# Performance work log

Measured on AMD Instinct MI355X. Metric: run time of the kernel, lower is better.

## Reference

```python
"""One inference step (1 trunk layer) of a hybrid causal decoder with Hymba-style parallel head groups.

Layer: x -> x + W_out[ concat( dilated sliding-window attention (3 dilation groups, denominator-weighted),
                               short gated conv mixer ) ]( RMSNorm(x) )
        -> + squared-ReLU MLP( RMSNorm(.) ) ; final RMSNorm.  No positional encoding (NoPE).

Inputs:
  x_prompt        (BATCH, SEQ, D_MODEL)          positions 0..SEQ-1
  x_sample        (DEC_BATCH, DEC_SEQ, D_MODEL)  positions PAST_LEN..PAST_LEN+DEC_SEQ-1
  cache_kv_w128   (DEPTH, DEC_BATCH, min(128, PAST_LEN), 2, HEADS_PER_GROUP, HEAD_DIM)   last rows of K/V (group w=128,d=1)
  cache_kv_w512   (DEPTH, DEC_BATCH, min(512, PAST_LEN), 2, HEADS_PER_GROUP, HEAD_DIM)   (group w=512,d=4)
  cache_kv_w2048  (DEPTH, DEC_BATCH, min(2048, PAST_LEN), 2, HEADS_PER_GROUP, HEAD_DIM)  (group w=2048,d=16)
  state_conv      (DEPTH, DEC_BATCH, CONV_K-1, CONV_CH)  last (width-1) conv input rows (C * h)
  weights: norm_attn_g (DEPTH,D), w_in (DEPTH,D,IN_WIDTH), conv_w (DEPTH,CONV_K,CONV_CH), w_out (DEPTH,MIX_WIDTH,D),
           norm_mlp_g (DEPTH,D), w_up (DEPTH,D,D_FF), w_down (DEPTH,D_FF,D), norm_final_g (D,)

Output tuple:
  (y_prompt        (BATCH, SEQ, D_MODEL),
   y_sample        (DEC_BATCH, DEC_SEQ, D_MODEL),
   new_kv_w128_p   (DEPTH, BATCH, min(128, SEQ), 2, H, HD),
   new_kv_w512_p   (DEPTH, BATCH, min(512, SEQ), 2, H, HD),
   new_kv_w2048_p  (DEPTH, BATCH, min(2048, SEQ), 2, H, HD),
   new_conv_p      (DEPTH, BATCH, CONV_K-1, CONV_CH),
   new_kv_w128_s   (DEPTH, DEC_BATCH, min(128, PAST_LEN+DEC_SEQ), 2, H, HD),
   new_kv_w512_s   (DEPTH, DEC_BATCH, min(512, PAST_LEN+DEC_SEQ), 2, H, HD),
   new_kv_w2048_s  (DEPTH, DEC_BATCH, min(2048, PAST_LEN+DEC_SEQ), 2, H, HD),
   new_conv_s      (DEPTH, DEC_BATCH, CONV_K-1, CONV_CH))
"""
import jax, jax.numpy as jnp
from jax import lax

D_MODEL = 1024
BATCH = 8
SEQ = 8192
DEPTH = 1
DEC_BATCH = 128
DEC_SEQ = 8
PAST_LEN = 8192

WINDOWS = (128, 512, 2048)
DILATIONS = (1, 4, 16)
N_GROUPS = 3
HEADS_PER_GROUP = 4
HEAD_DIM = D_MODEL // 16
GROUP_WIDTH = HEADS_PER_GROUP * HEAD_DIM
ATTN_WIDTH = N_GROUPS * GROUP_WIDTH
CONV_CH = D_MODEL - ATTN_WIDTH
MIX_WIDTH = ATTN_WIDTH + CONV_CH
CONV_K = 3
IN_WIDTH = 3 * ATTN_WIDTH + 3 * CONV_CH
SPLITS = (ATTN_WIDTH, 2 * ATTN_WIDTH, 3 * ATTN_WIDTH,
          3 * ATTN_WIDTH + CONV_CH, 3 * ATTN_WIDTH + 2 * CONV_CH)
D_FF = 4 * D_MODEL
QBLOCK = 128
EPS = 1e-6


def rmsnorm(x, g):
    xf = x.astype(jnp.float32)
    y = xf * lax.rsqrt(jnp.mean(xf * xf, axis=-1, keepdims=True) + EPS)
    return (y * g.astype(jnp.float32)).astype(x.dtype)


def dilated_group_attn(q, k_ctx, v_ctx, q_idx, dilation, n_keys):
    """q: [B,T,H,HD]; k_ctx,v_ctx: [B,N,H,HD]; q_idx: [T] context index of each query.
    Each query reads context rows at distances 0, d, 2d, ..., n_keys-1 times d (gathered by stride).
    Returns output [B,T,H,HD] and log softmax denominator [B,T,H]."""
    idx = q_idx[:, None] - dilation * jnp.arange(n_keys, dtype=jnp.int32)[None, :]
    valid = idx >= 0
    idx = jnp.maximum(idx, 0)
    k_g = jnp.take(k_ctx, idx, axis=1)
    v_g = jnp.take(v_ctx, idx, axis=1)
    s = jnp.einsum("bthd,btkhd->bhtk", q, k_g).astype(jnp.float32) * (HEAD_DIM ** -0.5)
    s = jnp.where(valid[None, None], s, -jnp.inf)
    lse = jax.nn.logsumexp(s, axis=-1)
    p = jnp.exp(s - lse[..., None])
    o = jnp.einsum("bhtk,btkhd->bthd", p.astype(v_ctx.dtype), v_g)
    return o, jnp.transpose(lse, (0, 2, 1))


def attend_groups(q, k_ctxs, v_ctxs, q_idxs):
    """q: [B,T,G,H,HD]. Runs the three (window, dilation) groups and weights each head slot's
    group outputs by their softmax denominators (softmax over groups of log-denominators)."""
    b, t = q.shape[0], q.shape[1]
    outs, lses = [], []
    for g in range(N_GROUPS):
        o, lse = dilated_group_attn(q[:, :, g], k_ctxs[g], v_ctxs[g], q_idxs[g],
                                    DILATIONS[g], WINDOWS[g] // DILATIONS[g] + 1)
        outs.append(o)
        lses.append(lse)
    o = jnp.stack(outs, axis=2)
    lse = jnp.stack(lses, axis=2)
    alpha = jax.nn.softmax(lse, axis=2)
    return (o * alpha[..., None].astype(o.dtype)).reshape(b, t, ATTN_WIDTH)


def mixing_sublayer(xn, kv_pasts, conv_past, w_in, conv_w, w_out, blocked):
    """Parallel head groups: one combined input projection, attention groups + gated conv, one output projection."""
    b, t, _ = xn.shape
    proj = jnp.einsum("btd,de->bte", xn, w_in)
    q, k, v, gate_b, gate_c, h = jnp.split(proj, SPLITS, axis=-1)
    q = q.reshape(b, t, N_GROUPS, HEADS_PER_GROUP, HEAD_DIM)
    k = k.reshape(b, t, N_GROUPS, HEADS_PER_GROUP, HEAD_DIM)
    v = v.reshape(b, t, N_GROUPS, HEADS_PER_GROUP, HEAD_DIM)

    k_ctxs, v_ctxs, q_idxs, new_kv = [], [], [], []
    for g in range(N_GROUPS):
        kv_new = jnp.stack([k[:, :, g], v[:, :, g]], axis=2)
        if kv_pasts is None:
            ctx = kv_new
            base = 0
        else:
            ctx = jnp.concatenate([kv_pasts[g], kv_new], axis=1)
            base = kv_pasts[g].shape[1]
        n_ctx = ctx.shape[1]
        k_ctxs.append(ctx[:, :, 0])
        v_ctxs.append(ctx[:, :, 1])
        q_idxs.append(base + jnp.arange(t, dtype=jnp.int32))
        new_kv.append(ctx[:, n_ctx - min(WINDOWS[g], n_ctx):])

    if blocked:
        def block_fn(start):
            qb = lax.dynamic_slice_in_dim(q, start, QBLOCK, axis=1)
            idx = start + jnp.arange(QBLOCK, dtype=jnp.int32)
            return attend_groups(qb, k_ctxs, v_ctxs, [idx] * N_GROUPS)
        starts = jnp.arange(t // QBLOCK, dtype=jnp.int32) * QBLOCK
        attn = lax.map(block_fn, starts)
        attn = jnp.transpose(attn, (1, 0, 2, 3)).reshape(b, t, ATTN_WIDTH)
    else:
        attn = attend_groups(q, k_ctxs, v_ctxs, q_idxs)

    u = gate_c * h
    past = jnp.zeros((b, CONV_K - 1, CONV_CH), u.dtype) if conv_past is None else conv_past
    cctx = jnp.concatenate([past, u], axis=1)
    y = conv_w[0] * cctx[:, 0:t]
    for j in range(1, CONV_K):
        y = y + conv_w[j] * cctx[:, j:j + t]
    conv_out = gate_b * y
    new_conv = cctx[:, cctx.shape[1] - (CONV_K - 1):]

    mixed = jnp.concatenate([attn, conv_out], axis=-1)
    return jnp.einsum("bte,ed->btd", mixed, w_out), new_kv, new_conv


def squared_relu_mlp(x, w_up, w_down):
    hdn = jnp.square(jax.nn.relu(jnp.einsum("btd,df->btf", x, w_up)))
    return jnp.einsum("btf,fd->btd", hdn, w_down)


def run_trunk(x, kv_caches, conv_state, norm_attn_g, w_in, conv_w, w_out,
              norm_mlp_g, w_up, w_down, norm_final_g, blocked):
    new_kv = [[], [], []]
    new_conv = []
    for l in range(DEPTH):
        kv_pasts = None if kv_caches is None else [c[l] for c in kv_caches]
        cpast = None if conv_state is None else conv_state[l]
        mix, kv_l, conv_l = mixing_sublayer(rmsnorm(x, norm_attn_g[l]), kv_pasts, cpast,
                                            w_in[l], conv_w[l], w_out[l], blocked)
        x = x + mix
        x = x + squared_relu_mlp(rmsnorm(x, norm_mlp_g[l]), w_up[l], w_down[l])
        for g in range(N_GROUPS):
            new_kv[g].append(kv_l[g])
        new_conv.append(conv_l)
    y = rmsnorm(x, norm_final_g)
    return (y, jnp.stack(new_kv[0]), jnp.stack(new_kv[1]), jnp.stack(new_kv[2]), jnp.stack(new_conv))


def setup_inputs(seed: int = 0) -> dict:
    key = jax.random.key(seed)
    ks = jax.random.split(key, 16)
    f32 = jnp.float32
    lens = [min(w, PAST_LEN) for w in WINDOWS]
    return {
        "x_prompt": jax.random.normal(ks[0], (BATCH, SEQ, D_MODEL), f32),
        "x_sample": jax.random.normal(ks[1], (DEC_BATCH, DEC_SEQ, D_MODEL), f32),
        "cache_kv_w128": jax.random.normal(ks[2], (DEPTH, DEC_BATCH, lens[0], 2, HEADS_PER_GROUP, HEAD_DIM), f32),
        "cache_kv_w512": jax.random.normal(ks[3], (DEPTH, DEC_BATCH, lens[1], 2, HEADS_PER_GROUP, HEAD_DIM), f32),
        "cache_kv_w2048": jax.random.normal(ks[4], (DEPTH, DEC_BATCH, lens[2], 2, HEADS_PER_GROUP, HEAD_DIM), f32),
        "state_conv": 0.5 * jax.random.normal(ks[5], (DEPTH, DEC_BATCH, CONV_K - 1, CONV_CH), f32),
        "norm_attn_g": 1.0 + 0.02 * jax.random.normal(ks[6], (DEPTH, D_MODEL), f32),
        "w_in": jax.random.normal(ks[7], (DEPTH, D_MODEL, IN_WIDTH), f32) * D_MODEL ** -0.5,
        "conv_w": jax.random.normal(ks[8], (DEPTH, CONV_K, CONV_CH), f32) * CONV_K ** -0.5,
        "w_out": jax.random.normal(ks[9], (DEPTH, MIX_WIDTH, D_MODEL), f32) * MIX_WIDTH ** -0.5,
        "norm_mlp_g": 1.0 + 0.02 * jax.random.normal(ks[10], (DEPTH, D_MODEL), f32),
        "w_up": jax.random.normal(ks[11], (DEPTH, D_MODEL, D_FF), f32) * D_MODEL ** -0.5,
        "w_down": jax.random.normal(ks[12], (DEPTH, D_FF, D_MODEL), f32) * D_FF ** -0.5,
        "norm_final_g": 1.0 + 0.02 * jax.random.normal(ks[13], (D_MODEL,), f32),
    }


def reference(x_prompt, x_sample, cache_kv_w128, cache_kv_w512, cache_kv_w2048, state_conv,
              norm_attn_g, w_in, conv_w, w_out, norm_mlp_g, w_up, w_down, norm_final_g):
    y_prompt, kv128_p, kv512_p, kv2048_p, conv_p = run_trunk(
        x_prompt, None, None, norm_attn_g, w_in, conv_w, w_out,
        norm_mlp_g, w_up, w_down, norm_final_g, True)
    y_sample, kv128_s, kv512_s, kv2048_s, conv_s = run_trunk(
        x_sample, [cache_kv_w128, cache_kv_w512, cache_kv_w2048], state_conv,
        norm_attn_g, w_in, conv_w, w_out, norm_mlp_g, w_up, w_down, norm_final_g, False)
    return (y_prompt, y_sample, kv128_p, kv512_p, kv2048_p, conv_p,
            kv128_s, kv512_s, kv2048_s, conv_s)
```

## Files before the change

### kernel.hip

```cpp
#include <hip/hip_runtime.h>
#include <cstdio>
#include <cstdint>
#include <hip/hip_cooperative_groups.h>
namespace cg = cooperative_groups;
namespace pg8 {
#define PG8_LAS __attribute__((address_space(3)))
typedef unsigned short bf16_t;
typedef short bf16x8 __attribute__((ext_vector_type(8)));
typedef float f32x4 __attribute__((ext_vector_type(4)));
typedef unsigned u32x4 __attribute__((ext_vector_type(4)));
constexpr int BM = 256, BK = 64, HALF = 128, HTB = HALF * BK * 2  , STAGE_BYTES = 8 * HTB, NXCD = 8, WGM = 8;

__host__ __device__ __forceinline__ int lds_byte(int r, int c) { const int st = (r >> 4) * 2 + (c >> 5), rr = r & 15, cc = c & 31, ob = rr * 64 + cc * 2; return st * 1024 + (ob ^ (((ob >> 9) & 1) << 5)); }
__host__ __device__ __forceinline__ void stage_rc(int b, int& R, int& C) { const int st = b / 1024, sb = b % 1024, swz = sb ^ (((sb >> 9) & 1) << 5); R = (st >> 1) * 16 + swz / 64; C = (st & 1) * 32 + (swz % 64) / 2; }
__host__ __device__ __forceinline__ int perm32(int rho) { const int n = rho >> 4, i = rho & 15; return 8 * (i >> 2) + 4 * n + (i & 3); }

struct Unit { int pm, pn, lin; };
struct Gemm { const bf16_t* A; const bf16_t* Bt; int M, N, K; };

struct StaticOrder {
    int nM, nN, nwg, G, c;
    __host__ __device__ void init(int M, int N, int G_, int c_) { nM = M / BM; nN = N / BM; nwg = nM * nN; G = G_; c = c_; }
    __host__ __device__ bool next(int i, Unit& u) const {
        const long L = (long)i * G + c; if (L >= nwg) return false;
        int wgid = (int)L; { const int q = nwg / NXCD, r = nwg % NXCD, xcd = wgid % NXCD, off = wgid / NXCD; wgid = (xcd < r ? xcd * (q + 1) : r * (q + 1) + (xcd - r) * q) + off; }
        const int nig = WGM * nN, gid = wgid / nig, fm = gid * WGM, gsz = (nM - fm) < WGM ? (nM - fm) : WGM;
        u.pm = fm + ((wgid % nig) % gsz); u.pn = (wgid % nig) / gsz; u.lin = (int)L; return true;
    }
    __device__ __forceinline__ void a_ready(const Unit&) const {}
    __device__ __forceinline__ void done(const Unit&) const {}
};

__device__ __forceinline__ unsigned cvt_pk_bf16(float lo, float hi) { unsigned r; asm volatile("v_cvt_pk_bf16_f32 %0, %1, %2" : "=v"(r) : "v"(lo), "v"(hi)); return r; }
typedef float f32x2 __attribute__((ext_vector_type(2)));
constexpr int NCP = 6, CP_CHUNK = 512 * NCP;
constexpr int CP_C0 = 128 * 5, CP_C1 = 128 * 21, CP_C2 = 128 * 85, CP_NCHUNK = CP_C0 + CP_C1 + CP_C2;
struct CopyJob { const float *s0, *s1, *s2; float *d0, *d1, *d2; int base; };
__device__ __forceinline__ void cp_chunk(const CopyJob& cj, int chunk, const float*& sp, float*& dp, int& so, int& dof) {
    chunk = chunk >= CP_NCHUNK ? CP_NCHUNK - 1 : chunk;
    if (chunk < CP_C0) { const int b = chunk / 5, k = (chunk - b * 5) * CP_CHUNK; sp = cj.s0; dp = cj.d0; so = ((b * 128 + 8) * 128 + k) * 16; dof = (b * 128 * 128 + k) * 16; }
    else if (chunk < CP_C0 + CP_C1) { const int i = chunk - CP_C0, b = i / 21, k = (i - b * 21) * CP_CHUNK; sp = cj.s1; dp = cj.d1; so = ((b * 512 + 8) * 128 + k) * 16; dof = (b * 512 * 128 + k) * 16; }
    else { const int i = chunk - CP_C0 - CP_C1, b = i / 85, k = (i - b * 85) * CP_CHUNK; sp = cj.s2; dp = cj.d2; so = ((b * 2048 + 8) * 128 + k) * 16; dof = (b * 2048 * 128 + k) * 16; }
}
template <int MODE> struct EpiScaleBf16 {
    static constexpr bool PERM = true, AFTER_DRAIN = false;
    bf16_t* O; int ldc; const float* rs; float eps; CopyJob cj;
    __device__ __forceinline__ void operator()(const f32x4 (&acc)[2][2][4][2], const Unit& u, int wr, int wc, int fr, int fq) const {
        const int row0 = u.pm * BM + wr * 64 + fr; const int col0 = u.pn * BM + wc * 32 + 8 * fq;
        float sc[8];
        if (MODE == 0) {
#pragma unroll
            for (int i = 0; i < 8; ++i) sc[i] = rs[row0 + (i >> 2) * HALF + (i & 3) * 16];
        } else {
            f32x4 pv[8];
#pragma unroll
            for (int i = 0; i < 8; ++i) pv[i] = *(const f32x4*)(rs + (size_t)(row0 + (i >> 2) * HALF + (i & 3) * 16) * 16 + 4 * fq);
#pragma unroll
            for (int i = 0; i < 8; ++i) { float ss = (pv[i][0] + pv[i][1]) + (pv[i][2] + pv[i][3]); ss += __shfl_xor(ss, 16); ss += __shfl_xor(ss, 32);
                sc[i] = __builtin_amdgcn_rsqf(ss * (1.0f / 1024.0f) + eps); }
        }
        u32x4 cpa[NCP], cpb[NCP]; const float *spa, *spb; float *dpa, *dpb; int soa, sob, doa, dob;
        { const int ch = __builtin_amdgcn_readfirstlane(2 * (cj.base + u.lin)); cp_chunk(cj, ch, spa, dpa, soa, doa); cp_chunk(cj, ch + 1, spb, dpb, sob, dob); }
        const int toff = threadIdx.x * 16;
        { const __amdgpu_buffer_rsrc_t ra = __builtin_amdgcn_make_buffer_rsrc((void*)spa, 0, 0x7fffffff, 0x00020000), rb = __builtin_amdgcn_make_buffer_rsrc((void*)spb, 0, 0x7fffffff, 0x00020000);
#pragma unroll
          for (int j = 0; j < NCP; ++j) cpa[j] = __builtin_amdgcn_raw_buffer_load_b128(ra, toff, soa + j * 8192, 0);
#pragma unroll
          for (int j = 0; j < NCP; ++j) cpb[j] = __builtin_amdgcn_raw_buffer_load_b128(rb, toff, sob + j * 8192, 0); }
        asm volatile("" ::: "memory");
#pragma unroll
        for (int ai = 0; ai < 2; ++ai)
#pragma unroll
            for (int m = 0; m < 4; ++m) { const int row = row0 + ai * HALF + m * 16; const float s1 = sc[ai * 4 + m];
                bf16_t* rowp = O + (size_t)row * ldc + col0;
#pragma unroll
                for (int bj = 0; bj < 2; ++bj) { f32x4 v0 = acc[ai][bj][m][0] * s1, v1 = acc[ai][bj][m][1] * s1;
                    if (MODE == 1) {
#pragma unroll
                        for (int e = 0; e < 4; ++e) { const float x0 = fmaxf(v0[e], 0.f), x1 = fmaxf(v1[e], 0.f); v0[e] = x0 * x0; v1[e] = x1 * x1; } }
                    u32x4 w; w.x = cvt_pk_bf16(v0[0], v0[1]); w.y = cvt_pk_bf16(v0[2], v0[3]); w.z = cvt_pk_bf16(v1[0], v1[1]); w.w = cvt_pk_bf16(v1[2], v1[3]);
                    *(u32x4*)(rowp + bj * HALF) = w; } }
        asm volatile("" ::: "memory");
        { const __amdgpu_buffer_rsrc_t ra = __builtin_amdgcn_make_buffer_rsrc((void*)dpa, 0, 0x7fffffff, 0x00020000), rb = __builtin_amdgcn_make_buffer_rsrc((void*)dpb, 0, 0x7fffffff, 0x00020000);
#pragma unroll
          for (int j = 0; j < NCP; ++j) __builtin_amdgcn_raw_buffer_store_b128(cpa[j], ra, toff, doa + j * 8192, 0);
#pragma unroll
          for (int j = 0; j < NCP; ++j) __builtin_amdgcn_raw_buffer_store_b128(cpb[j], rb, toff, dob + j * 8192, 0); }
    }
};
template <bool WB> struct EpiRes {
    static constexpr bool PERM = false, AFTER_DRAIN = false;
    const float* base0; const float* base1; int split_row; float* out; bf16_t* xb; float* stats;
    __device__ __forceinline__ void operator()(const f32x4 (&acc)[2][2][4][2], const Unit& u, int wr, int wc, int fr, int fq) const {
        typedef unsigned u32x2v __attribute__((ext_vector_type(2)));
        const int col0 = u.pn * BM + wc * 32 + 4 * fq; const int rt0 = u.pm * BM;
        const float* base = rt0 < split_row ? base0 : base1; const int rsub = rt0 < split_row ? 0 : split_row;
#pragma unroll
        for (int ai = 0; ai < 2; ++ai)
#pragma unroll
            for (int m = 0; m < 4; ++m) { const int r = rt0 + ai * HALF + wr * 64 + m * 16 + fr; const size_t off = (size_t)r * 1024 + col0, offb = (size_t)(r - rsub) * 1024 + col0; float ss = 0.f;
#pragma unroll
                for (int bj = 0; bj < 2; ++bj)
#pragma unroll
                    for (int n = 0; n < 2; ++n) { const f32x4 bs = *(const f32x4*)(base + offb + bj * HALF + n * 16); const f32x4 o = bs + acc[ai][bj][m][n];
                        *(f32x4*)(out + off + bj * HALF + n * 16) = o;
                        if (WB) { u32x2v w; w.x = cvt_pk_bf16(o[0], o[1]); w.y = cvt_pk_bf16(o[2], o[3]); *(u32x2v*)(xb + off + bj * HALF + n * 16) = w; }
                        ss += (o[0] * o[0] + o[1] * o[1]) + (o[2] * o[2] + o[3] * o[3]); }
                ss += __shfl_xor(ss, 16); ss += __shfl_xor(ss, 32);
                if (fq == 0) stats[(size_t)r * 16 + u.pn * 4 + wc] = ss;
                if (m & 1) asm volatile("" ::: "memory"); }
    }
};

template <class Epi, class Sched, bool ALIGN_EPI = false, bool SP2 = false>
__device__ __forceinline__ void gemm_phase(PG8_LAS unsigned char* lds, const Gemm g, const Sched& S, const Epi& E) {
    const int tid = threadIdx.x, wid = __builtin_amdgcn_readfirstlane(tid >> 6), lane = tid & 63, wr = wid >> 2, wc = wid & 3, fr = lane & 15, fq = lane >> 4;
    const int K = g.K, nt = K / BK;
    unsigned voffA[2], voffB[2];
#pragma unroll
    for (int i = 0; i < 2; ++i) { int R, C; stage_rc(tid * 16 + i * 8192, R, C); const int Rb = Epi::PERM ? ((R & ~31) + perm32(R & 31)) : R;
        voffA[i] = (unsigned)(R * K + C) * 2u; voffB[i] = (unsigned)(Rb * K + C) * 2u; }
    const size_t kstep = (size_t)(BK * 2);
    const size_t hstep = (size_t)HALF * K * 2;
    const size_t tstep = 2 * hstep;
    const unsigned ldsw = (unsigned)wid * 1024u;
    const int aoff = lds_byte(wr * 64 + fr, fq * 8), boff = lds_byte(wc * 32 + fr, fq * 8);
#define PG8_SA(b, h) (((b) * 2 + (h)) * HTB)
#define PG8_SB(b, h) ((4 + (b) * 2 + (h)) * HTB)
#define PG8_STAGE(bufoff, gbase, voff) do { _Pragma("unroll") for (int _i = 0; _i < 2; ++_i) \
        __builtin_amdgcn_global_load_lds((const unsigned*)((const char*)(gbase) + (voff)[_i]), (PG8_LAS unsigned*)(lds + (bufoff) + ldsw + _i * 8192), 16, 0, 0); } while (0)
#define PG8_LDA(dst, b, h) do { _Pragma("unroll") for (int m = 0; m < 4; ++m) _Pragma("unroll") for (int k = 0; k < 2; ++k) dst[m][k] = *(const PG8_LAS bf16x8*)(lds + PG8_SA(b, h) + aoff + m * 2048 + k * 1024); } while (0)
#define PG8_LDB(dst, b, h) do { _Pragma("unroll") for (int n = 0; n < 2; ++n) _Pragma("unroll") for (int k = 0; k < 2; ++k) dst[n][k] = *(const PG8_LAS bf16x8*)(lds + PG8_SB(b, h) + boff + n * 2048 + k * 1024); } while (0)
#define PG8_MMA(ai, bj, At, Bt) do { __builtin_amdgcn_s_setprio(1); _Pragma("unroll") for (int m = 0; m < 4; ++m) _Pragma("unroll") for (int n = 0; n < 2; ++n) _Pragma("unroll") for (int k = 0; k < 2; ++k) \
        acc[ai][bj][m][n] = __builtin_amdgcn_mfma_f32_16x16x32_bf16(Bt[n][k], At[m][k], acc[ai][bj][m][n], 0, 0, 0); __builtin_amdgcn_s_setprio(0); } while (0)
#define PG8_WAIT_V(n) asm volatile("s_waitcnt vmcnt(" #n ")" ::: "memory")
#define PG8_WAIT_L(n) asm volatile("s_waitcnt lgkmcnt(" #n ")" ::: "memory")
#define PG8_BAR __builtin_amdgcn_s_barrier()
#define PG8_SCHED __builtin_amdgcn_sched_barrier(0)
    Unit cur, nxt; int ui = 0;
    if (!S.next(0, cur)) return;
    f32x4 acc[2][2][4][2];
#pragma unroll
    for (int a = 0; a < 2; ++a)
#pragma unroll
        for (int b = 0; b < 2; ++b)
#pragma unroll
            for (int m = 0; m < 4; ++m)
#pragma unroll
                for (int n = 0; n < 2; ++n) acc[a][b][m][n] = (f32x4){0.f, 0.f, 0.f, 0.f};
    bf16x8 At[4][2], B0[2][2], B1[2][2];
    const char* cA = (const char*)g.A + (size_t)cur.pm * tstep; const char* cB = (const char*)g.Bt + (size_t)cur.pn * tstep;
    S.a_ready(cur);
    if constexpr (SP2) {
        PG8_STAGE(PG8_SB(0, 0), cB, voffB); PG8_STAGE(PG8_SB(0, 1), cB + hstep, voffB); PG8_STAGE(PG8_SA(0, 0), cA, voffA); PG8_STAGE(PG8_SA(0, 1), cA + hstep, voffA);
        if (wr == 1) PG8_BAR;
        PG8_WAIT_V(2); PG8_BAR;
        PG8_STAGE(PG8_SB(1, 0), cB + kstep, voffB); PG8_STAGE(PG8_SA(1, 0), cA + kstep, voffA); PG8_STAGE(PG8_SB(1, 1), cB + hstep + kstep, voffB);
        PG8_WAIT_V(6); PG8_BAR;
    } else {
        PG8_STAGE(PG8_SB(0, 0), cB, voffB); PG8_STAGE(PG8_SA(0, 0), cA, voffA); PG8_STAGE(PG8_SB(0, 1), cB + hstep, voffB); PG8_STAGE(PG8_SA(0, 1), cA + hstep, voffA);
        if (wr == 1) PG8_BAR;
        PG8_WAIT_V(4); PG8_BAR;
        PG8_STAGE(PG8_SB(1, 0), cB + kstep, voffB); PG8_STAGE(PG8_SA(1, 0), cA + kstep, voffA); PG8_STAGE(PG8_SB(1, 1), cB + hstep + kstep, voffB);
        PG8_WAIT_V(6); PG8_BAR;
    }
    for (;;) {
        const bool has_next = S.next(ui + 1, nxt);
        const char* nA = has_next ? (const char*)g.A + (size_t)nxt.pm * tstep : cA; const char* nB = has_next ? (const char*)g.Bt + (size_t)nxt.pn * tstep : cB;
        for (int t = 0; t < nt; t += 2) {
            const bool last = (t == nt - 2);
            const char* a1 = cA + (size_t)(t + 1) * kstep;
            const char* a2 = last ? nA : cA + (size_t)(t + 2) * kstep; const char* b2 = last ? nB : cB + (size_t)(t + 2) * kstep;
            const char* a3 = a2 + kstep; const char* b3 = b2 + kstep;
            if (last && has_next) S.a_ready(nxt);
            if constexpr (SP2) {
            PG8_LDB(B0, 0, 0); PG8_LDB(B1, 0, 1); PG8_SCHED; PG8_LDA(At, 0, 0); PG8_STAGE(PG8_SA(1, 1), a1 + hstep, voffA);
            PG8_WAIT_V(8); PG8_WAIT_L(0); PG8_BAR; PG8_MMA(0, 0, At, B0); PG8_MMA(0, 1, At, B1); PG8_BAR; PG8_SCHED;
            PG8_LDA(At, 0, 1); PG8_STAGE(PG8_SB(0, 0), b2, voffB); PG8_STAGE(PG8_SB(0, 1), b2 + hstep, voffB); PG8_STAGE(PG8_SA(0, 0), a2, voffA);
            PG8_WAIT_V(8); PG8_WAIT_L(0); PG8_BAR; PG8_MMA(1, 0, At, B0); PG8_MMA(1, 1, At, B1); PG8_BAR; PG8_SCHED;
            PG8_LDB(B0, 1, 0); PG8_LDB(B1, 1, 1); PG8_SCHED; PG8_LDA(At, 1, 0); PG8_STAGE(PG8_SA(0, 1), a2 + hstep, voffA);
            PG8_WAIT_V(8); PG8_WAIT_L(0); PG8_BAR; PG8_MMA(0, 0, At, B0); PG8_MMA(0, 1, At, B1); PG8_BAR; PG8_SCHED;
            PG8_LDA(At, 1, 1); PG8_STAGE(PG8_SB(1, 0), b3, voffB); PG8_STAGE(PG8_SB(1, 1), b3 + hstep, voffB); PG8_STAGE(PG8_SA(1, 0), a3, voffA);
            PG8_WAIT_V(8); PG8_WAIT_L(0); PG8_BAR; PG8_MMA(1, 0, At, B0); PG8_MMA(1, 1, At, B1); PG8_BAR; PG8_SCHED;
            } else {
            PG8_LDB(B0, 0, 0); PG8_SCHED; PG8_LDA(At, 0, 0); PG8_STAGE(PG8_SA(1, 1), a1 + hstep, voffA);
            PG8_WAIT_L(8); PG8_BAR; PG8_WAIT_L(0); PG8_MMA(0, 0, At, B0); PG8_BAR; PG8_SCHED;
            PG8_LDB(B1, 0, 1); PG8_STAGE(PG8_SB(0, 0), b2, voffB);
            PG8_BAR; PG8_WAIT_L(0); PG8_MMA(0, 1, At, B1); PG8_BAR;
            PG8_LDA(At, 0, 1); PG8_STAGE(PG8_SA(0, 0), a2, voffA);
            PG8_BAR; PG8_WAIT_L(0); PG8_MMA(1, 0, At, B0); PG8_BAR; PG8_SCHED;
            PG8_STAGE(PG8_SB(0, 1), b2 + hstep, voffB);
            PG8_WAIT_V(6); PG8_BAR; PG8_MMA(1, 1, At, B1); PG8_BAR;
            PG8_LDB(B0, 1, 0); PG8_SCHED; PG8_LDA(At, 1, 0); PG8_STAGE(PG8_SA(0, 1), a2 + hstep, voffA);
            PG8_WAIT_L(8); PG8_BAR; PG8_WAIT_L(0); PG8_MMA(0, 0, At, B0); PG8_BAR; PG8_SCHED;
            PG8_LDB(B1, 1, 1); PG8_STAGE(PG8_SB(1, 0), b3, voffB);
            PG8_BAR; PG8_WAIT_L(0); PG8_MMA(0, 1, At, B1); PG8_BAR;
            PG8_LDA(At, 1, 1); PG8_STAGE(PG8_SA(1, 0), a3, voffA);
            PG8_BAR; PG8_WAIT_L(0); PG8_MMA(1, 0, At, B0); PG8_BAR; PG8_SCHED;
            PG8_STAGE(PG8_SB(1, 1), b3 + hstep, voffB);
            PG8_WAIT_V(6); PG8_BAR; PG8_MMA(1, 1, At, B1); PG8_BAR;
            }
        }
        if constexpr (ALIGN_EPI) { if (wr == 0) PG8_BAR; }
        if constexpr (!Epi::AFTER_DRAIN) { E(acc, cur, wr, wc, fr, fq); S.done(cur); }
        if (!has_next) break;
#pragma unroll
        for (int a = 0; a < 2; ++a)
#pragma unroll
            for (int b = 0; b < 2; ++b)
#pragma unroll
                for (int m = 0; m < 4; ++m)
#pragma unroll
                    for (int n = 0; n < 2; ++n) acc[a][b][m][n] = (f32x4){0.f, 0.f, 0.f, 0.f};
        cur = nxt; cA = nA; cB = nB; ++ui;
        if constexpr (ALIGN_EPI) { if (wr == 1) PG8_BAR; }
    }
    PG8_WAIT_V(0);
    if constexpr (!ALIGN_EPI) { if (wr == 0) PG8_BAR; }
    PG8_BAR;
    if constexpr (Epi::AFTER_DRAIN) { E.fused(acc, cur, wr, wc, fr, fq, lds, wid, lane); S.done(cur); }
#undef PG8_SA
#undef PG8_SB
#undef PG8_STAGE
#undef PG8_LDA
#undef PG8_LDB
#undef PG8_MMA
#undef PG8_WAIT_V
#undef PG8_WAIT_L
#undef PG8_BAR
#undef PG8_SCHED
}
}
#ifndef PG8_SP2
#define PG8_SP2 true
#endif
#ifndef PG8_ALIGN
#define PG8_ALIGN true
#endif
#ifndef PROBE_REP
#define PROBE_REP -1
#endif
#ifndef REP_A
#define REP_A 1
#endif
#ifndef REP_B
#define REP_B 1
#endif
#ifndef REP_C
#define REP_C 1
#endif
#ifndef PROBE_P2MASK
#define PROBE_P2MASK 0
#endif
#ifndef MK_N_LAUNCHES
#define MK_N_LAUNCHES 1
#endif

constexpr int D = 1024, FF = 4096, NIN = 3072;
constexpr int MP = 8 * 8192, MS = 128 * 8, M = MP + MS;
constexpr int TP = 8192;
constexpr float EPS = 1e-6f;
constexpr int NWAVES = 8;
#define GAS __attribute__((address_space(1)))
#define LAS __attribute__((address_space(3)))
typedef unsigned short bf16;
typedef unsigned v4u __attribute__((ext_vector_type(4)));
typedef unsigned v2u __attribute__((ext_vector_type(2)));
typedef float f32x4 __attribute__((ext_vector_type(4)));
typedef short bf16x8 __attribute__((ext_vector_type(8)));
typedef short s16x4 __attribute__((ext_vector_type(4)));
typedef float f32x16 __attribute__((ext_vector_type(16)));

constexpr size_t MiB = 1u << 20;
constexpr size_t WS_WIN = 0, WS_WOUT = 6 * MiB, WS_WUP = 8 * MiB, WS_WDN = 16 * MiB;
constexpr size_t WS_RSTD0 = 24 * MiB;
constexpr size_t WS_ST1 = 25 * MiB, WS_ST2 = 30 * MiB;
constexpr size_t WS_LSE = 35 * MiB;
constexpr size_t WS_XB = 40 * MiB;
constexpr size_t WS_PROJ = 172 * MiB;
constexpr size_t WS_MIX = 564 * MiB;
constexpr size_t WS_HB = 696 * MiB;
constexpr size_t WS_END = 1220 * MiB;
static_assert(WS_XB + (size_t)M * D * 2 <= WS_PROJ && WS_PROJ + (size_t)M * NIN * 2 <= WS_MIX && WS_MIX + (size_t)M * D * 2 <= WS_HB && WS_HB + (size_t)M * FF * 2 <= WS_END, "d_ws map");
static_assert(WS_ST1 + (size_t)M * 64 <= WS_ST2 && WS_ST2 + (size_t)M * 64 <= WS_LSE && WS_LSE + (size_t)M * 48 <= WS_XB, "d_ws map 2");

constexpr size_t O_Y = 0;
constexpr size_t O_KVP0 = (size_t)M * D;
constexpr size_t O_KVP1 = O_KVP0 + 8ull * 128 * 512;
constexpr size_t O_KVP2 = O_KVP1 + 8ull * 512 * 512;
constexpr size_t O_CVP = O_KVP2 + 8ull * 2048 * 512;
constexpr size_t O_KVS0 = O_CVP + 8ull * 2 * 256;
constexpr size_t O_KVS1 = O_KVS0 + 128ull * 128 * 512;
constexpr size_t O_KVS2 = O_KVS1 + 128ull * 512 * 512;
constexpr size_t O_CVS = O_KVS2 + 128ull * 2048 * 512;
constexpr size_t O_END = O_CVS + 128ull * 2 * 256;

constexpr int LDS_BYTES = 163840;

__device__ __forceinline__ unsigned f2bf(float f) { unsigned u = __builtin_bit_cast(unsigned, f); return (u + 0x7fffu + ((u >> 16) & 1u)) >> 16; }
__device__ __forceinline__ unsigned pk2(float lo, float hi) { return f2bf(lo) | (f2bf(hi) << 16); }
__device__ __forceinline__ float bflo(unsigned w) { return __builtin_bit_cast(float, w << 16); }
__device__ __forceinline__ float bfhi(unsigned w) { return __builtin_bit_cast(float, w & 0xffff0000u); }
__device__ __forceinline__ float wave_sum(float v) {
#pragma unroll
    for (int o = 1; o < 64; o <<= 1) v += __shfl_xor(v, o);
    return v;
}

__device__ __forceinline__ unsigned att_cvtpk(float lo, float hi) { typedef float f2 __attribute__((ext_vector_type(2))); typedef __bf16 b2 __attribute__((ext_vector_type(2))); f2 v = {lo, hi}; b2 b = __builtin_convertvector(v, b2); return __builtin_bit_cast(unsigned, b); }
__device__ __forceinline__ const float* pick3(int g, const float* a, const float* b, const float* c) { return g == 0 ? a : (g == 1 ? b : c); }
struct Frame {
    LAS unsigned char* lds;
    int tid, lane, wave, vcu, G;
    const float *xp, *xs, *c0, *c1, *c2, *sconv, *g_attn, *w_in, *conv_w, *w_out, *g_mlp, *w_up, *w_down, *g_fin;
    float* out;
    bf16 *Win_t, *Wout_t, *Wup_t, *Wdn_t, *XB, *PROJ, *MIX, *HB;
    float *RSTD0, *ST1, *ST2, *LSE;
};

__device__ __forceinline__ void p0_transpose_item(const float* W, const float* gk, int K, int N, bf16* WT, LAS float* scr, int item, int lane) {
    const int nblk = N / 32, kb = item / nblk, nb = item % nblk, k0 = 64 * kb, n0 = 32 * nb;
#pragma unroll 8
    for (int i = 0; i < 32; ++i) { const int kk = 2 * i + (lane >> 5); float v = W[(size_t)(k0 + kk) * N + n0 + (lane & 31)]; if (gk) v *= gk[k0 + kk]; scr[kk * 33 + (lane & 31)] = v; }
    asm volatile("s_waitcnt lgkmcnt(0)" ::: "memory");
    const int c = lane & 7;
#pragma unroll
    for (int j = 0; j < 4; ++j) { const int n = (lane >> 3) + 8 * j; const LAS float* s = scr + (8 * c) * 33 + n;
        v4u o; o.x = pk2(s[0 * 33], s[1 * 33]); o.y = pk2(s[2 * 33], s[3 * 33]); o.z = pk2(s[4 * 33], s[5 * 33]); o.w = pk2(s[6 * 33], s[7 * 33]);
        *(v4u*)(WT + (size_t)(n0 + n) * K + k0 + 8 * c) = o; }
    asm volatile("s_waitcnt lgkmcnt(0)" ::: "memory");
}
__device__ __forceinline__ void p0_prologue(Frame& F) {
    LAS float* scr = (LAS float*)(F.lds + F.wave * 16384);
    const int gw = F.vcu * NWAVES + F.wave, NGW = F.G * NWAVES;
    constexpr int I_IN = (D / 64) * (NIN / 32), I_O = (D / 64) * (D / 32), I_UP = (D / 64) * (FF / 32), I_DN = (FF / 64) * (D / 32);
    constexpr int NITEMS = I_IN + I_O + I_UP + I_DN;
    for (int it = gw; it < NITEMS; it += NGW) {
        int r = it;
        if (r < I_IN) { p0_transpose_item(F.w_in, F.g_attn, D, NIN, F.Win_t, scr, r, F.lane); continue; } r -= I_IN;
        if (r < I_O) { p0_transpose_item(F.w_out, nullptr, D, D, F.Wout_t, scr, r, F.lane); continue; } r -= I_O;
        if (r < I_UP) { p0_transpose_item(F.w_up, F.g_mlp, D, FF, F.Wup_t, scr, r, F.lane); continue; } r -= I_UP;
        p0_transpose_item(F.w_down, nullptr, FF, D, F.Wdn_t, scr, r, F.lane);
    }
    for (int m0 = gw * 4; m0 < M; m0 += NGW * 4) {
        const float* xrow = m0 < MP ? F.xp + (size_t)m0 * D : F.xs + (size_t)(m0 - MP) * D;
        f32x4 v[4][4]; float s[4];
#pragma unroll
        for (int r = 0; r < 4; ++r)
#pragma unroll
            for (int j = 0; j < 4; ++j) v[r][j] = ((const f32x4*)(xrow + (size_t)r * D))[F.lane + 64 * j];
#pragma unroll
        for (int r = 0; r < 4; ++r) { float t = 0.f;
#pragma unroll
            for (int j = 0; j < 4; ++j) t += (v[r][j].x * v[r][j].x + v[r][j].y * v[r][j].y) + (v[r][j].z * v[r][j].z + v[r][j].w * v[r][j].w);
            s[r] = wave_sum(t); }
#pragma unroll
        for (int r = 0; r < 4; ++r) { v2u* o8 = (v2u*)(F.XB + (size_t)(m0 + r) * D) + F.lane;
#pragma unroll
            for (int j = 0; j < 4; ++j) { v2u w; w.x = att_cvtpk(v[r][j].x, v[r][j].y); w.y = att_cvtpk(v[r][j].z, v[r][j].w); o8[64 * j] = w; }
            if (F.lane == 0) F.RSTD0[m0 + r] = __builtin_amdgcn_rsqf(s[r] * (1.0f / D) + EPS); }
    }
}

namespace att {
constexpr int VP = 128;
constexpr int WTILE = 160 * VP;
constexpr float C2 = 0.125f * 1.4426950408889634f;
typedef __amdgpu_buffer_rsrc_t rsrc_t;
__device__ __forceinline__ rsrc_t mk_rsrc(const void* p) { return __builtin_amdgcn_make_buffer_rsrc((void*)p, 0, 0x7fffffff, 0x00020000); }
__device__ __forceinline__ v4u bld16(rsrc_t r, int voff, int soff) { return __builtin_amdgcn_raw_buffer_load_b128(r, voff, soff, 0); }
__device__ __forceinline__ v2u bld8(rsrc_t r, int voff, int soff) { return __builtin_amdgcn_raw_buffer_load_b64(r, voff, soff, 0); }
__device__ __forceinline__ int crow(int r, int hi) { return (r & 3) + 8 * (r >> 2) + 4 * hi; }
__device__ __forceinline__ s16x4 vtr(const LAS unsigned char* p) { return __builtin_bit_cast(s16x4, __builtin_amdgcn_ds_read_tr16_b64_v4i16((LAS s16x4*)p)); }
__device__ __forceinline__ unsigned cvtpk(float lo, float hi) { typedef float f2 __attribute__((ext_vector_type(2))); typedef __bf16 b2 __attribute__((ext_vector_type(2))); f2 v = {lo, hi}; b2 b = __builtin_convertvector(v, b2); return __builtin_bit_cast(unsigned, b); }

__device__ __forceinline__ void prompt_tile(const rsrc_t rp, bf16* __restrict__ mixed, float* __restrict__ lse, LAS unsigned char* wl, int b, int g, int h, int r, int j, int lane) {
    const int a = lane & 31, hi = lane >> 5, s = 2 * g, qs = 32 * j, rowb = b * TP, colq = g * 256 + h * 64, l8 = lane >> 3, c8 = lane & 7;
    constexpr int RB = NIN * 2;
    const int vo = (rowb + (l8 << s) + r) * RB + colq * 2 + c8 * 16;
    v4u qraw[4], kraw[20], va[12], vb[8];
#pragma unroll
    for (int i = 0; i < 4; ++i) qraw[i] = bld16(rp, vo, ((qs + 8 * i) << s) * RB);
#pragma unroll
    for (int i = 0; i < 20; ++i) { int ii = qs - 128 + 8 * i; ii = ii < 0 ? 0 : ii;
        kraw[i] = bld16(rp, vo + 768 * 2, (ii << s) * RB); }
    const int wsw = l8 * VP + ((c8 ^ l8) * 16), rsw = a * VP;
#pragma unroll
    for (int i = 0; i < 4; ++i) *(LAS v4u*)(wl + 8 * i * VP + wsw) = qraw[i];
    bf16x8 qf[4];
#pragma unroll
    for (int d0 = 0; d0 < 4; ++d0) qf[d0] = *(const LAS bf16x8*)(wl + rsw + (((2 * d0 + hi) ^ (a & 7)) * 16));
#pragma unroll
    for (int i = 0; i < 20; ++i) *(LAS v4u*)(wl + 8 * i * VP + wsw) = kraw[i];
    asm volatile("" ::: "memory");
#pragma unroll
    for (int i = 0; i < 12; ++i) { int ii = qs - 128 + 8 * i; ii = ii < 0 ? 0 : ii; va[i] = bld16(rp, vo + 1536 * 2, (ii << s) * RB); }
    f32x16 S[5];
#pragma unroll
    for (int kb = 0; kb < 5; ++kb) { f32x16 acc = {};
#pragma unroll
        for (int d0 = 0; d0 < 4; ++d0) { const bf16x8 kf = *(const LAS bf16x8*)(wl + 32 * kb * VP + rsw + (((2 * d0 + hi) ^ (a & 7)) * 16)); acc = __builtin_amdgcn_mfma_f32_32x32x16_bf16(kf, qf[d0], acc, 0, 0, 0); }
        S[kb] = acc; }
    float mr = -INFINITY; float bias[5];
#pragma unroll
    for (int kb = 0; kb < 5; ++kb) { const bool bv = (qs - 128 + 32 * kb) >= 0; bias[kb] = bv ? 0.f : -INFINITY; float bm = -INFINITY;
#pragma unroll
        for (int rr = 0; rr < 16; ++rr) { const int key = crow(rr, hi); float v = S[kb][rr];
            if (kb == 0) { v = key >= a ? v : -INFINITY; S[kb][rr] = v; } if (kb == 4) { v = key <= a ? v : -INFINITY; S[kb][rr] = v; }
            bm = fmaxf(bm, v); }
        mr = bv ? fmaxf(mr, bm) : mr; }
    mr = fmaxf(mr, __shfl_xor(mr, 32));
    const float mxs = mr * C2;
    float l = 0.f; v4u pw[5][2];
#pragma unroll
    for (int kb = 0; kb < 5; ++kb) { const float nb = bias[kb] - mxs; float p[16];
#pragma unroll
        for (int rr = 0; rr < 16; ++rr) { p[rr] = __builtin_amdgcn_exp2f(__builtin_fmaf(S[kb][rr], C2, nb)); l += p[rr]; }
#pragma unroll
        for (int st = 0; st < 2; ++st) { pw[kb][st].x = cvtpk(p[8 * st + 0], p[8 * st + 1]); pw[kb][st].y = cvtpk(p[8 * st + 2], p[8 * st + 3]); pw[kb][st].z = cvtpk(p[8 * st + 4], p[8 * st + 5]); pw[kb][st].w = cvtpk(p[8 * st + 6], p[8 * st + 7]); } }
    l += __shfl_xor(l, 32);
#pragma unroll
    for (int i = 0; i < 8; ++i) { int ii = qs - 32 + 8 * i; ii = ii < 0 ? 0 : ii; vb[i] = bld16(rp, vo + 1536 * 2, (ii << s) * RB); }
#pragma unroll
    for (int i = 0; i < 12; ++i) *(LAS v4u*)(wl + (8 * i + l8) * VP + c8 * 16) = va[i];
    f32x16 o[2]; o[0] = f32x16{}; o[1] = f32x16{};
    const LAS unsigned char* vbase = wl + (4 * hi + ((lane & 15) >> 2)) * VP + (16 * ((lane >> 4) & 1) + 4 * (lane & 3)) * 2;
#pragma unroll
    for (int kb = 0; kb < 5; ++kb) {
        if (kb == 3) {
#pragma unroll
            for (int i = 0; i < 8; ++i) *(LAS v4u*)(wl + (96 + 8 * i + l8) * VP + c8 * 16) = vb[i]; }
#pragma unroll
        for (int st = 0; st < 2; ++st) {
            const bf16x8 pa = __builtin_bit_cast(bf16x8, pw[kb][st]);
#pragma unroll
            for (int cc = 0; cc < 2; ++cc) {
                const s16x4 lo = vtr(vbase + (32 * kb + 16 * st) * VP + cc * 64), hh = vtr(vbase + (32 * kb + 16 * st + 8) * VP + cc * 64);
                const bf16x8 vf = (bf16x8){lo[0], lo[1], lo[2], lo[3], hh[0], hh[1], hh[2], hh[3]};
                o[cc] = __builtin_amdgcn_mfma_f32_32x32x16_bf16(pa, vf, o[cc], 0, 0, 0);
            }
        }
    }
    const float linv = 1.0f / l;
#pragma unroll
    for (int rr = 0; rr < 16; ++rr) { const int q = crow(rr, hi); const float li = __shfl(linv, q);
        const unsigned w = cvtpk(o[0][rr] * li, o[1][rr] * li); LAS bf16* op = (LAS bf16*)(wl + q * VP) + a; op[0] = (bf16)(w & 0xffffu); op[32] = (bf16)(w >> 16); }
#pragma unroll
    for (int i = 0; i < 4; ++i) { const v4u ov = *(const LAS v4u*)(wl + (8 * i + l8) * VP + c8 * 16);
        *(v4u*)(mixed + (size_t)(rowb + ((qs + 8 * i + l8) << s) + r) * D + colq + c8 * 8) = ov; }
    if (hi == 0) lse[(size_t)(rowb + ((qs + a) << s) + r) * 12 + g * 4 + h] = mxs + __builtin_amdgcn_logf(l);
}

__device__ __forceinline__ f32x4 kv_row(const rsrc_t rc, const rsrc_t rp, bool maybe_new, int W, int b, int idx, int sel, int g, int h, int c) {
    if (maybe_new) { const bool nw = idx >= W; const int idc = nw ? W - 1 : idx;
        const f32x4 cv = __builtin_bit_cast(f32x4, bld16(rc, ((b * W + idc) * 2 + sel) * 1024 + (h * 64 + 4 * c) * 4, 0));
        const v2u pw = bld8(rp, (MP + b * 8 + (nw ? idx - W : 0)) * (NIN * 2) + (768 + sel * 768 + g * 256 + h * 64 + 4 * c) * 2, 0);
        const f32x4 pv = {bflo(pw.x), bfhi(pw.x), bflo(pw.y), bfhi(pw.y)};
        return nw ? pv : cv; }
    return __builtin_bit_cast(f32x4, bld16(rc, ((b * W + idx) * 2 + sel) * 1024 + (h * 64 + 4 * c) * 4, 0));
}
__device__ __forceinline__ void sample_task(Frame& F, const rsrc_t rp, int task, const int lane) {
    const int t = task & 7, h = (task >> 3) & 3, bg = task >> 5, g = bg % 3, b = bg / 3;
    const int rg = lane >> 4, c = lane & 15;
    const int W = 128 << (2 * g), sh = 2 * g;
    const rsrc_t rc = mk_rsrc(pick3(g, F.c0, F.c1, F.c2));
    const int qrow = MP + b * 8 + t;
    f32x4 q; { const v2u w = bld8(rp, qrow * (NIN * 2) + (g * 256 + h * 64 + 4 * c) * 2, 0); q = (f32x4){bflo(w.x), bfhi(w.x), bflo(w.y), bfhi(w.y)}; }
    f32x4 kv[33]; float sc[33];
#pragma unroll
    for (int i = 0; i < 33; ++i) { int j = 4 * i + rg; j = j > 128 ? 128 : j; kv[i] = kv_row(rc, rp, i < 2, W, b, W + t - (j << sh), 0, g, h, c); }
#pragma unroll
    for (int i = 0; i < 33; ++i) { float p = (kv[i][0] * q[0] + kv[i][1] * q[1]) + (kv[i][2] * q[2] + kv[i][3] * q[3]);
        p += __shfl_xor(p, 1); p += __shfl_xor(p, 2); p += __shfl_xor(p, 4); p += __shfl_xor(p, 8);
        sc[i] = (4 * i + rg) <= 128 ? p * C2 : -INFINITY; }
#pragma unroll
    for (int i = 0; i < 33; ++i) { int j = 4 * i + rg; j = j > 128 ? 128 : j; kv[i] = kv_row(rc, rp, i < 2, W, b, W + t - (j << sh), 1, g, h, c); }
    float mx = sc[0];
#pragma unroll
    for (int i = 1; i < 33; ++i) mx = fmaxf(mx, sc[i]);
    mx = fmaxf(mx, __shfl_xor(mx, 16)); mx = fmaxf(mx, __shfl_xor(mx, 32));
    float l = 0.f;
#pragma unroll
    for (int i = 0; i < 33; ++i) { sc[i] = __builtin_amdgcn_exp2f(sc[i] - mx); l += sc[i]; }
    l += __shfl_xor(l, 16); l += __shfl_xor(l, 32);
    f32x4 o = {0.f, 0.f, 0.f, 0.f};
#pragma unroll
    for (int i = 0; i < 33; ++i) o += kv[i] * sc[i];
#pragma unroll
    for (int e = 0; e < 4; ++e) { float v = o[e]; v += __shfl_xor(v, 16); v += __shfl_xor(v, 32); o[e] = v; }
    const float li = 1.0f / l;
    if (rg == 0) { v2u w; w.x = cvtpk(o[0] * li, o[1] * li); w.y = cvtpk(o[2] * li, o[3] * li); *(v2u*)(F.MIX + (size_t)qrow * D + g * 256 + h * 64 + 4 * c) = w; }
    if (lane == 0) F.LSE[(size_t)qrow * 12 + g * 4 + h] = mx + __builtin_amdgcn_logf(l);
}
}

__device__ __forceinline__ void unpack8(const v4u w, float (&f)[8]) { f[0] = bflo(w.x); f[1] = bfhi(w.x); f[2] = bflo(w.y); f[3] = bfhi(w.y); f[4] = bflo(w.z); f[5] = bfhi(w.z); f[6] = bflo(w.w); f[7] = bfhi(w.w); }
__device__ __forceinline__ void conv_u(const bf16* proj, size_t row, int ch, float (&u)[8]) {
    float cf[8], hf[8]; unpack8(*(const v4u*)(proj + row * NIN + 2560 + 8 * ch), cf); unpack8(*(const v4u*)(proj + row * NIN + 2816 + 8 * ch), hf);
#pragma unroll
    for (int e = 0; e < 8; ++e) u[e] = cf[e] * hf[e];
}
__device__ __forceinline__ void ld8f(const float* p, float (&u)[8]) { const f32x4 a = *(const f32x4*)p, b = *(const f32x4*)(p + 4); u[0] = a[0]; u[1] = a[1]; u[2] = a[2]; u[3] = a[3]; u[4] = b[0]; u[5] = b[1]; u[6] = b[2]; u[7] = b[3]; }

__device__ __forceinline__ void p2_mixers(Frame& F, const int mask) {
    int tid_ = F.tid; asm volatile("" : "+v"(tid_));
    const int lane_ = tid_ & 63;
    const int gt = F.vcu * (NWAVES * 64) + tid_, NGT = F.G * NWAVES * 64;
    const int gw = F.vcu * NWAVES + F.wave, NGW = F.G * NWAVES;
    const att::rsrc_t rp = att::mk_rsrc(F.PROJ);
    if (mask & 1) { LAS unsigned char* wl = F.lds + F.wave * att::WTILE;
      for (int T_ = gw; T_ < 8 * 12 * 256 * REP_A; T_ += NGW) { const int T = T_ % (8 * 12 * 256);
        const int sub = T & 255, bgh = T >> 8, h = bgh & 3, g = (bgh >> 2) % 3, b = bgh / 12;
        const int tpc = 256 >> (2 * g), r = sub / tpc, j = sub % tpc;
        att::prompt_tile(rp, F.MIX, F.LSE, wl, b, g, h, r, j, lane_);
      } }
    if (mask & 2) for (int task = gw; task < 128 * 12 * 8 * REP_B; task += NGW) att::sample_task(F, rp, task % (128 * 12 * 8), lane_);
    if (mask & 4) for (int it_ = gt; it_ < (M / 4) * 32 * REP_C; it_ += NGT) { const int it = it_ % ((M / 4) * 32);
        const int ch = it & 31, row0 = (it >> 5) * 4; const bool smp = row0 >= MP;
        const int t0 = smp ? ((row0 - MP) & 7) : (row0 & (TP - 1)), b = smp ? ((row0 - MP) >> 3) : (row0 >> 13);
        v4u cw[6], hw[6], bw[4];
#pragma unroll
        for (int k = 0; k < 6; ++k) { const int row = row0 - 2 + k; if (k >= 2 || t0 > 0) { cw[k] = *(const v4u*)(F.PROJ + (size_t)row * NIN + 2560 + 8 * ch); hw[k] = *(const v4u*)(F.PROJ + (size_t)row * NIN + 2816 + 8 * ch); } else { cw[k] = (v4u){0u, 0u, 0u, 0u}; hw[k] = cw[k]; } }
#pragma unroll
        for (int k = 0; k < 4; ++k) bw[k] = *(const v4u*)(F.PROJ + (size_t)(row0 + k) * NIN + 2304 + 8 * ch);
        float w0[8], w1[8], w2[8]; ld8f(F.conv_w + 8 * ch, w0); ld8f(F.conv_w + 256 + 8 * ch, w1); ld8f(F.conv_w + 512 + 8 * ch, w2);
        float u[6][8];
#pragma unroll
        for (int k = 0; k < 6; ++k) { float cf[8], hf[8]; unpack8(cw[k], cf); unpack8(hw[k], hf);
#pragma unroll
            for (int e = 0; e < 8; ++e) u[k][e] = cf[e] * hf[e]; }
        if (smp && t0 == 0) { ld8f(F.sconv + ((size_t)b * 2 + 0) * 256 + 8 * ch, u[0]); ld8f(F.sconv + ((size_t)b * 2 + 1) * 256 + 8 * ch, u[1]); }
#pragma unroll
        for (int k = 0; k < 4; ++k) { float bg[8], y[8]; unpack8(bw[k], bg);
#pragma unroll
            for (int e = 0; e < 8; ++e) y[e] = bg[e] * (w0[e] * u[k][e] + w1[e] * u[k + 1][e] + w2[e] * u[k + 2][e]);
            v4u o; o.x = att::cvtpk(y[0], y[1]); o.y = att::cvtpk(y[2], y[3]); o.z = att::cvtpk(y[4], y[5]); o.w = att::cvtpk(y[6], y[7]);
            *(v4u*)(F.MIX + (size_t)(row0 + k) * D + 768 + 8 * ch) = o; }
    }
    if (mask & 8) for (int g = 0; g < 3; ++g) {
        const int W = 128 << (2 * g); float* dst = F.out + (g == 0 ? O_KVP0 : (g == 1 ? O_KVP1 : O_KVP2));
        { const int NK = 8 * W * 64;
          for (int it0 = gt; it0 < NK; it0 += 4 * NGT) { v4u w[4];
#pragma unroll
            for (int k = 0; k < 4; ++k) { const int it = it0 + k * NGT; if (it < NK) { const int ch = it & 31, sel = (it >> 5) & 1, br = it >> 6, rr = br % W, b = br / W;
                w[k] = *(const v4u*)(F.PROJ + ((size_t)b * TP + TP - W + rr) * NIN + 768 + sel * 768 + g * 256 + 8 * ch); } }
#pragma unroll
            for (int k = 0; k < 4; ++k) { const int it = it0 + k * NGT; if (it < NK) { float f[8]; unpack8(w[k], f);
                float* o = dst + (size_t)it * 8; *(f32x4*)o = (f32x4){f[0], f[1], f[2], f[3]}; *(f32x4*)(o + 4) = (f32x4){f[4], f[5], f[6], f[7]}; } } } }
        float* dsts = F.out + (g == 0 ? O_KVS0 : (g == 1 ? O_KVS1 : O_KVS2));
        for (int it = gt; it < 128 * 8 * 64; it += NGT) { const int ch = it & 31, sel = (it >> 5) & 1, bt = it >> 6, t = bt & 7, b = bt >> 3;
            float f[8]; unpack8(*(const v4u*)(F.PROJ + ((size_t)MP + b * 8 + t) * NIN + 768 + sel * 768 + g * 256 + 8 * ch), f);
            float* o = dsts + (((size_t)b * W + (W - 8 + t)) * 2 + sel) * 256 + 8 * ch; *(f32x4*)o = (f32x4){f[0], f[1], f[2], f[3]}; *(f32x4*)(o + 4) = (f32x4){f[4], f[5], f[6], f[7]}; }
    }
    for (int it = gt; it < 8 * 2 * 32; it += NGT) { const int ch = it & 31, j = (it >> 5) & 1, b = it >> 6; float u[8]; conv_u(F.PROJ, (size_t)b * TP + TP - 2 + j, ch, u);
        float* o = F.out + O_CVP + (size_t)it * 8; *(f32x4*)o = (f32x4){u[0], u[1], u[2], u[3]}; *(f32x4*)(o + 4) = (f32x4){u[4], u[5], u[6], u[7]}; }
    for (int it = gt; it < 128 * 2 * 32; it += NGT) { const int ch = it & 31, j = (it >> 5) & 1, b = it >> 6; float u[8]; conv_u(F.PROJ, (size_t)MP + b * 8 + 6 + j, ch, u);
        float* o = F.out + O_CVS + (size_t)it * 8; *(f32x4*)o = (f32x4){u[0], u[1], u[2], u[3]}; *(f32x4*)(o + 4) = (f32x4){u[4], u[5], u[6], u[7]}; }
}
__device__ __forceinline__ void p2b_alpha(Frame& F) {
    const int gt = F.vcu * (NWAVES * 64) + F.tid, NGT = F.G * NWAVES * 64; constexpr int NIT = M * 32;
    for (int it0 = gt; it0 < NIT; it0 += 4 * NGT) {
        float ls[4][3]; v4u mw[4][3];
#pragma unroll
        for (int k = 0; k < 4; ++k) { const int it = it0 + k * NGT; if (it < NIT) { const int row = it >> 5, h = (it >> 3) & 3, ch = it & 7;
#pragma unroll
            for (int g = 0; g < 3; ++g) { ls[k][g] = F.LSE[(size_t)row * 12 + 4 * g + h]; mw[k][g] = *(const v4u*)(F.MIX + (size_t)row * D + g * 256 + h * 64 + 8 * ch); } } }
#pragma unroll
        for (int k = 0; k < 4; ++k) { const int it = it0 + k * NGT; if (it < NIT) { const int row = it >> 5, h = (it >> 3) & 3, ch = it & 7;
            const float mx = fmaxf(ls[k][0], fmaxf(ls[k][1], ls[k][2])); const float e0 = __builtin_amdgcn_exp2f(ls[k][0] - mx), e1 = __builtin_amdgcn_exp2f(ls[k][1] - mx), e2 = __builtin_amdgcn_exp2f(ls[k][2] - mx);
            const float inv = 1.0f / (e0 + e1 + e2); const float al[3] = {e0 * inv, e1 * inv, e2 * inv};
#pragma unroll
            for (int g = 0; g < 3; ++g) { float f[8]; unpack8(mw[k][g], f);
                v4u o; o.x = att::cvtpk(f[0] * al[g], f[1] * al[g]); o.y = att::cvtpk(f[2] * al[g], f[3] * al[g]); o.z = att::cvtpk(f[4] * al[g], f[5] * al[g]); o.w = att::cvtpk(f[6] * al[g], f[7] * al[g]);
                *(v4u*)(F.MIX + (size_t)row * D + g * 256 + h * 64 + 8 * ch) = o; } } }
    }
}
__device__ __forceinline__ void p6_final(Frame& F) {
    const int gw = F.vcu * NWAVES + F.wave, NGW = F.G * NWAVES;
    f32x4 gf[4];
#pragma unroll
    for (int j = 0; j < 4; ++j) gf[j] = ((const f32x4*)F.g_fin)[F.lane + 64 * j];
    for (int m0 = gw * 4; m0 < M; m0 += NGW * 4) {
        float sp[4]; f32x4 v[4][4];
#pragma unroll
        for (int r = 0; r < 4; ++r) sp[r] = F.ST2[(size_t)(m0 + r) * 16 + (F.lane & 15)];
#pragma unroll
        for (int r = 0; r < 4; ++r)
#pragma unroll
            for (int j = 0; j < 4; ++j) v[r][j] = ((const f32x4*)(F.out + (size_t)(m0 + r) * D))[F.lane + 64 * j];
#pragma unroll
        for (int r = 0; r < 4; ++r) { float ss = sp[r]; ss += __shfl_xor(ss, 1); ss += __shfl_xor(ss, 2); ss += __shfl_xor(ss, 4); ss += __shfl_xor(ss, 8);
            const float rstd = __builtin_amdgcn_rsqf(ss * (1.0f / D) + EPS);
#pragma unroll
            for (int j = 0; j < 4; ++j) ((f32x4*)(F.out + (size_t)(m0 + r) * D))[F.lane + 64 * j] = v[r][j] * rstd * gf[j]; }
    }
}

struct Args { const float* in[14]; float* out; unsigned char* ws; int ph_lo, ph_hi, probe, pad; };
__global__ void __launch_bounds__(NWAVES * 64, 2) mega_fwd(Args args) {
    extern __shared__ __attribute__((aligned(16))) unsigned char lds[];
    cg::grid_group grid = cg::this_grid();
    Frame F;
    F.lds = (LAS unsigned char*)lds;
    F.tid = threadIdx.x; F.lane = F.tid & 63; F.wave = __builtin_amdgcn_readfirstlane(F.tid >> 6);
    F.G = gridDim.x; { const int bx = blockIdx.x; F.vcu = (F.G % 8 == 0) ? (bx % 8) * (F.G / 8) + bx / 8 : bx; }
    unsigned char* ws = args.ws;
    F.xp = args.in[0]; F.xs = args.in[1]; F.c0 = args.in[2]; F.c1 = args.in[3]; F.c2 = args.in[4]; F.sconv = args.in[5]; F.g_attn = args.in[6]; F.w_in = args.in[7];
    F.conv_w = args.in[8]; F.w_out = args.in[9]; F.g_mlp = args.in[10]; F.w_up = args.in[11]; F.w_down = args.in[12]; F.g_fin = args.in[13]; F.out = args.out;
    F.Win_t = (bf16*)(ws + WS_WIN); F.Wout_t = (bf16*)(ws + WS_WOUT); F.Wup_t = (bf16*)(ws + WS_WUP); F.Wdn_t = (bf16*)(ws + WS_WDN);
    F.XB = (bf16*)(ws + WS_XB); F.PROJ = (bf16*)(ws + WS_PROJ); F.MIX = (bf16*)(ws + WS_MIX); F.HB = (bf16*)(ws + WS_HB);
    F.RSTD0 = (float*)(ws + WS_RSTD0); F.ST1 = (float*)(ws + WS_ST1); F.ST2 = (float*)(ws + WS_ST2); F.LSE = (float*)(ws + WS_LSE);
    const int lo = args.ph_lo, hi = args.ph_hi;
#define IN(k) (lo <= (k) && (k) < hi)
#define SEAM(k) do { if (IN(k) && IN((k) + 1)) grid.sync(); } while (0)

    if (IN(0)) { p0_prologue(F); if (PROBE_REP == 0) p0_prologue(F); }
    SEAM(0);
    if (IN(1)) {
        pg8::Gemm g{F.XB, F.Win_t, M, NIN, D}; pg8::StaticOrder S; S.init(M, NIN, F.G, (int)blockIdx.x);
        pg8::EpiScaleBf16<0> E{F.PROJ, NIN, F.RSTD0, EPS, pg8::CopyJob{F.c0, F.c1, F.c2, F.out + O_KVS0, F.out + O_KVS1, F.out + O_KVS2, 0}};
        pg8::gemm_phase<pg8::EpiScaleBf16<0>, pg8::StaticOrder, PG8_ALIGN, PG8_SP2>(F.lds, g, S, E);
        if (PROBE_REP == 1) { __syncthreads(); pg8::gemm_phase<pg8::EpiScaleBf16<0>, pg8::StaticOrder, PG8_ALIGN, PG8_SP2>(F.lds, g, S, E); }
    }
    SEAM(1);
    if (IN(2)) p2_mixers(F, 15);
    SEAM(2);
    if (IN(3)) p2b_alpha(F);
    SEAM(3);
    if (IN(4)) {
        pg8::Gemm g{F.MIX, F.Wout_t, M, D, D}; pg8::StaticOrder S; S.init(M, D, F.G, (int)blockIdx.x);
        pg8::EpiRes<true> E{F.xp, F.xs, MP, F.out, F.XB, F.ST1};
        pg8::gemm_phase<pg8::EpiRes<true>, pg8::StaticOrder, PG8_ALIGN, PG8_SP2>(F.lds, g, S, E);
    }
    SEAM(4);
    if (IN(5)) {
        pg8::Gemm g{F.XB, F.Wup_t, M, FF, D}; pg8::StaticOrder S; S.init(M, FF, F.G, (int)blockIdx.x);
        pg8::EpiScaleBf16<1> E{F.HB, FF, F.ST1, EPS, pg8::CopyJob{F.c0, F.c1, F.c2, F.out + O_KVS0, F.out + O_KVS1, F.out + O_KVS2, (M / 256) * (NIN / 256)}};
        pg8::gemm_phase<pg8::EpiScaleBf16<1>, pg8::StaticOrder, PG8_ALIGN, PG8_SP2>(F.lds, g, S, E);
    }
    SEAM(5);
    if (IN(6)) {
        pg8::Gemm g{F.HB, F.Wdn_t, M, D, FF}; pg8::StaticOrder S; S.init(M, D, F.G, (int)blockIdx.x);
        pg8::EpiRes<false> E{F.out, F.out, 1 << 30, F.out, nullptr, F.ST2};
        pg8::gemm_phase<pg8::EpiRes<false>, pg8::StaticOrder, PG8_ALIGN, PG8_SP2>(F.lds, g, S, E);
    }
    SEAM(6);
    if (IN(7)) p6_final(F);
#undef IN
#undef SEAM
}

extern "C" void kernel_launch(void* const* d_in, const int* in_sizes, int n_in, void* d_out, int out_size, void* d_ws, size_t ws_size, hipStream_t stream) {
    static int grid = 0;
    if (grid == 0) {
        if (n_in != 14 || in_sizes[0] != MP * D || (size_t)out_size != O_END || ws_size < WS_END) { fprintf(stderr, "kernel_launch: unexpected shapes (n_in %d, in0 %d, out %d, ws %zu); nothing launched\n", n_in, n_in > 0 ? in_sizes[0] : -1, out_size, ws_size); grid = -1; return; }
        int dev = 0, cus = 0, per_cu = 0;
        if (hipGetDevice(&dev) != hipSuccess || hipDeviceGetAttribute(&cus, hipDeviceAttributeMultiprocessorCount, dev) != hipSuccess) { grid = -1; return; }
        if (hipFuncSetAttribute((const void*)mega_fwd, hipFuncAttributeMaxDynamicSharedMemorySize, LDS_BYTES) != hipSuccess) { fprintf(stderr, "kernel_launch: hipFuncSetAttribute failed\n"); grid = -1; return; }
        if (hipOccupancyMaxActiveBlocksPerMultiprocessor(&per_cu, (const void*)mega_fwd, NWAVES * 64, LDS_BYTES) != hipSuccess || per_cu < 1) { fprintf(stderr, "kernel_launch: occupancy query failed (%d)\n", per_cu); (void)hipGetLastError(); grid = -1; return; }
        grid = cus;
    }
    if (grid < 0) return;
    Args a{};
    for (int i = 0; i < 14; ++i) a.in[i] = (const float*)d_in[i];
    a.out = (float*)d_out; a.ws = (unsigned char*)d_ws; a.probe = PROBE_P2MASK;
    if (MK_N_LAUNCHES == 1) {
        a.ph_lo = 0; a.ph_hi = 8;
        void* kargs[] = {&a};
        const hipError_t e = hipLaunchCooperativeKernel((const void*)mega_fwd, dim3(grid), dim3(NWAVES * 64), kargs, LDS_BYTES, stream);
        if (e != hipSuccess) fprintf(stderr, "kernel_launch: cooperative launch failed: %s (grid %d)\n", hipGetErrorString(e), grid);
    } else {
        for (int p = 0; p < 8; ++p) { a.ph_lo = p; a.ph_hi = p + 1; hipLaunchKernelGGL(mega_fwd, dim3(grid), dim3(NWAVES * 64), LDS_BYTES, stream, a); }
    }
}
```

Baseline: 2.576 ms.

## Write permuted QKV layout for prompt attention, fuse alpha pass, add split-K scaffolding

The input-projection epilogue now also writes the prompt Q/K/V tiles into a separate head-major, dilation-permuted buffer. This lets prompt attention tiles and the KV cache copy load contiguous rows instead of strided dilated rows. The separate alpha-weighting phase and its grid barrier are removed, with that work folded into the mixer phase. Sample attention is restructured into per-group tasks, and stream-K style split-K machinery (partials plus atomic counters) is added but configured with S=1, so it stays inactive. The extra permuted writes add memory traffic and workspace.

Result: faster. 2.521 ms (-2.1%).

```diff
diff --git a/kernel.hip b/kernel.hip
--- a/kernel.hip
+++ b/kernel.hip
@@ -15,17 +15,20 @@
 __host__ __device__ __forceinline__ void stage_rc(int b, int& R, int& C) { const int st = b / 1024, sb = b % 1024, swz = sb ^ (((sb >> 9) & 1) << 5); R = (st >> 1) * 16 + swz / 64; C = (st & 1) * 32 + (swz % 64) / 2; }
 __host__ __device__ __forceinline__ int perm32(int rho) { const int n = rho >> 4, i = rho & 15; return 8 * (i >> 2) + 4 * n + (i & 3); }
 
-struct Unit { int pm, pn, lin; };
-struct Gemm { const bf16_t* A; const bf16_t* Bt; int M, N, K; };
+struct Unit { int pm, pn, lin, ks, ns; };
+struct Gemm { const bf16_t* A; const bf16_t* Bt; int M, N, K; float* part; unsigned* cnt; };
 
 struct StaticOrder {
-    int nM, nN, nwg, G, c;
-    __host__ __device__ void init(int M, int N, int G_, int c_) { nM = M / BM; nN = N / BM; nwg = nM * nN; G = G_; c = c_; }
+    int nM, nN, nwg, G, c, nfull, S, nitems;
+    __host__ __device__ void init(int M, int N, int G_, int c_, int S_ = 1) { nM = M / BM; nN = N / BM; nwg = nM * nN; G = G_; c = c_; S = S_; nfull = S_ > 1 ? (nwg / G_) * G_ : nwg; nitems = nfull + (nwg - nfull) * S_; }
     __host__ __device__ bool next(int i, Unit& u) const {
-        const long L = (long)i * G + c; if (L >= nwg) return false;
-        int wgid = (int)L; { const int q = nwg / NXCD, r = nwg % NXCD, xcd = wgid % NXCD, off = wgid / NXCD; wgid = (xcd < r ? xcd * (q + 1) : r * (q + 1) + (xcd - r) * q) + off; }
+        const long L = (long)i * G + c; if (L >= nitems) return false;
+        int wgid = (int)L; u.ks = 0; u.ns = 1;
+        if (wgid >= nfull) { const int e = wgid - nfull; wgid = nfull + e / S; u.ks = e % S; u.ns = S; }
+        u.lin = wgid;
+        { const int q = nwg / NXCD, r = nwg % NXCD, xcd = wgid % NXCD, off = wgid / NXCD; wgid = (xcd < r ? xcd * (q + 1) : r * (q + 1) + (xcd - r) * q) + off; }
         const int nig = WGM * nN, gid = wgid / nig, fm = gid * WGM, gsz = (nM - fm) < WGM ? (nM - fm) : WGM;
-        u.pm = fm + ((wgid % nig) % gsz); u.pn = (wgid % nig) / gsz; u.lin = (int)L; return true;
+        u.pm = fm + ((wgid % nig) % gsz); u.pn = (wgid % nig) / gsz; return true;
     }
     __device__ __forceinline__ void a_ready(const Unit&) const {}
     __device__ __forceinline__ void done(const Unit&) const {}
@@ -44,7 +47,7 @@
 }
 template <int MODE> struct EpiScaleBf16 {
     static constexpr bool PERM = true, AFTER_DRAIN = false;
-    bf16_t* O; int ldc; const float* rs; float eps; CopyJob cj;
+    bf16_t* O; int ldc; const float* rs; float eps; CopyJob cj; bf16_t* QKVP; int perm_rows;
     __device__ __forceinline__ void operator()(const f32x4 (&acc)[2][2][4][2], const Unit& u, int wr, int wc, int fr, int fq) const {
         const int row0 = u.pm * BM + wr * 64 + fr; const int col0 = u.pn * BM + wc * 32 + 8 * fq;
         float sc[8];
@@ -60,7 +63,7 @@
                 sc[i] = __builtin_amdgcn_rsqf(ss * (1.0f / 1024.0f) + eps); }
         }
         u32x4 cpa[NCP], cpb[NCP]; const float *spa, *spb; float *dpa, *dpb; int soa, sob, doa, dob;
-        { const int ch = __builtin_amdgcn_readfirstlane(2 * (cj.base + u.lin)); cp_chunk(cj, ch, spa, dpa, soa, doa); cp_chunk(cj, ch + 1, spb, dpb, sob, dob); }
+        { const int ch = __builtin_amdgcn_readfirstlane(u.ns > 1 ? CP_NCHUNK : 2 * (cj.base + u.lin)); cp_chunk(cj, ch, spa, dpa, soa, doa); cp_chunk(cj, ch + 1, spb, dpb, sob, dob); }
         const int toff = threadIdx.x * 16;
         { const __amdgpu_buffer_rsrc_t ra = __builtin_amdgcn_make_buffer_rsrc((void*)spa, 0, 0x7fffffff, 0x00020000), rb = __builtin_amdgcn_make_buffer_rsrc((void*)spb, 0, 0x7fffffff, 0x00020000);
 #pragma unroll
@@ -72,14 +75,17 @@
         for (int ai = 0; ai < 2; ++ai)
 #pragma unroll
             for (int m = 0; m < 4; ++m) { const int row = row0 + ai * HALF + m * 16; const float s1 = sc[ai * 4 + m];
-                bf16_t* rowp = O + (size_t)row * ldc + col0;
+                bf16_t* rowp = O + (size_t)row * ldc + col0; int bjs = HALF;
+                if (MODE == 0 && QKVP != nullptr && u.pn < 9 && u.pm * BM < perm_rows) {
+                    const int sel = u.pn / 3, g = u.pn - 3 * sel, sh = 2 * g, b = row >> 13, t = row & 8191, prow = (t & ((1 << sh) - 1)) * (8192 >> sh) + (t >> sh);
+                    rowp = QKVP + ((size_t)((((sel * 3 + g) * 4 + (wc >> 1)) * 8 + b) * 8192 + prow)) * 64 + (wc & 1) * 32 + 8 * fq; bjs = 2 * 8 * 8192 * 64; }
 #pragma unroll
                 for (int bj = 0; bj < 2; ++bj) { f32x4 v0 = acc[ai][bj][m][0] * s1, v1 = acc[ai][bj][m][1] * s1;
                     if (MODE == 1) {
 #pragma unroll
                         for (int e = 0; e < 4; ++e) { const float x0 = fmaxf(v0[e], 0.f), x1 = fmaxf(v1[e], 0.f); v0[e] = x0 * x0; v1[e] = x1 * x1; } }
                     u32x4 w; w.x = cvt_pk_bf16(v0[0], v0[1]); w.y = cvt_pk_bf16(v0[2], v0[3]); w.z = cvt_pk_bf16(v1[0], v1[1]); w.w = cvt_pk_bf16(v1[2], v1[3]);
-                    *(u32x4*)(rowp + bj * HALF) = w; } }
+                    *(u32x4*)(rowp + (size_t)bj * bjs) = w; } }
         asm volatile("" ::: "memory");
         { const __amdgpu_buffer_rsrc_t ra = __builtin_amdgcn_make_buffer_rsrc((void*)dpa, 0, 0x7fffffff, 0x00020000), rb = __builtin_amdgcn_make_buffer_rsrc((void*)dpb, 0, 0x7fffffff, 0x00020000);
 #pragma unroll
@@ -115,7 +121,7 @@
 template <class Epi, class Sched, bool ALIGN_EPI = false, bool SP2 = false>
 __device__ __forceinline__ void gemm_phase(PG8_LAS unsigned char* lds, const Gemm g, const Sched& S, const Epi& E) {
     const int tid = threadIdx.x, wid = __builtin_amdgcn_readfirstlane(tid >> 6), lane = tid & 63, wr = wid >> 2, wc = wid & 3, fr = lane & 15, fq = lane >> 4;
-    const int K = g.K, nt = K / BK;
+    const int K = g.K;
     unsigned voffA[2], voffB[2];
 #pragma unroll
     for (int i = 0; i < 2; ++i) { int R, C; stage_rc(tid * 16 + i * 8192, R, C); const int Rb = Epi::PERM ? ((R & ~31) + perm32(R & 31)) : R;
@@ -149,7 +155,8 @@
 #pragma unroll
                 for (int n = 0; n < 2; ++n) acc[a][b][m][n] = (f32x4){0.f, 0.f, 0.f, 0.f};
     bf16x8 At[4][2], B0[2][2], B1[2][2];
-    const char* cA = (const char*)g.A + (size_t)cur.pm * tstep; const char* cB = (const char*)g.Bt + (size_t)cur.pn * tstep;
+    int nt = K / BK / cur.ns; size_t koff = (size_t)cur.ks * nt * kstep;
+    const char* cA = (const char*)g.A + (size_t)cur.pm * tstep + koff; const char* cB = (const char*)g.Bt + (size_t)cur.pn * tstep + koff;
     S.a_ready(cur);
     if constexpr (SP2) {
         PG8_STAGE(PG8_SB(0, 0), cB, voffB); PG8_STAGE(PG8_SB(0, 1), cB + hstep, voffB); PG8_STAGE(PG8_SA(0, 0), cA, voffA); PG8_STAGE(PG8_SA(0, 1), cA + hstep, voffA);
@@ -166,7 +173,8 @@
     }
     for (;;) {
         const bool has_next = S.next(ui + 1, nxt);
-        const char* nA = has_next ? (const char*)g.A + (size_t)nxt.pm * tstep : cA; const char* nB = has_next ? (const char*)g.Bt + (size_t)nxt.pn * tstep : cB;
+        const int nnt = has_next ? K / BK / nxt.ns : nt; const size_t nkoff = has_next ? (size_t)nxt.ks * nnt * kstep : 0;
+        const char* nA = has_next ? (const char*)g.A + (size_t)nxt.pm * tstep + nkoff : cA; const char* nB = has_next ? (const char*)g.Bt + (size_t)nxt.pn * tstep + nkoff : cB;
         for (int t = 0; t < nt; t += 2) {
             const bool last = (t == nt - 2);
             const char* a1 = cA + (size_t)(t + 1) * kstep;
@@ -202,7 +210,51 @@
             }
         }
         if constexpr (ALIGN_EPI) { if (wr == 0) PG8_BAR; }
-        if constexpr (!Epi::AFTER_DRAIN) { E(acc, cur, wr, wc, fr, fq); S.done(cur); }
+        if constexpr (!Epi::AFTER_DRAIN) {
+            bool do_epi = true;
+            if (cur.ns > 1) {
+                const int tt = cur.lin - S.nfull;
+                unsigned* part = (unsigned*)g.part + ((size_t)(tt * cur.ns + cur.ks) * 8 + wid) * 8192 + lane;
+#pragma unroll
+                for (int a = 0; a < 2; ++a)
+#pragma unroll
+                    for (int b = 0; b < 2; ++b)
+#pragma unroll
+                        for (int m = 0; m < 4; ++m)
+#pragma unroll
+                            for (int n = 0; n < 2; ++n)
+#pragma unroll
+                                for (int e = 0; e < 4; ++e) { const float fv = acc[a][b][m][n][e]; __hip_atomic_store(part + ((((a * 2 + b) * 4 + m) * 2 + n) * 4 + e) * 64, __float_as_uint(fv), __ATOMIC_RELAXED, __HIP_MEMORY_SCOPE_AGENT); }
+                asm volatile("s_waitcnt vmcnt(0)" ::: "memory");
+                unsigned old = 0u; if (lane == 0) old = __hip_atomic_fetch_add(g.cnt + tt * 8 + wid, 1u, __ATOMIC_RELAXED, __HIP_MEMORY_SCOPE_AGENT);
+                old = (unsigned)__builtin_amdgcn_readfirstlane((int)old);
+                do_epi = (old == (unsigned)(cur.ns - 1));
+                if (do_epi) {
+                    __builtin_amdgcn_fence(__ATOMIC_ACQUIRE, "agent");
+#pragma unroll
+                    for (int a = 0; a < 2; ++a)
+#pragma unroll
+                        for (int b = 0; b < 2; ++b)
+#pragma unroll
+                            for (int m = 0; m < 4; ++m)
+#pragma unroll
+                                for (int n = 0; n < 2; ++n) acc[a][b][m][n] = (f32x4){0.f, 0.f, 0.f, 0.f};
+#pragma unroll 1
+                    for (int k = 0; k < cur.ns; ++k) { unsigned* pk = (unsigned*)g.part + ((size_t)(tt * cur.ns + k) * 8 + wid) * 8192 + lane;
+#pragma unroll
+                        for (int a = 0; a < 2; ++a)
+#pragma unroll
+                            for (int b = 0; b < 2; ++b)
+#pragma unroll
+                                for (int m = 0; m < 4; ++m)
+#pragma unroll
+                                    for (int n = 0; n < 2; ++n)
+#pragma unroll
+                                        for (int e = 0; e < 4; ++e) { const unsigned uv = __hip_atomic_load(pk + ((((a * 2 + b) * 4 + m) * 2 + n) * 4 + e) * 64, __ATOMIC_RELAXED, __HIP_MEMORY_SCOPE_AGENT); acc[a][b][m][n][e] += __uint_as_float(uv); } }
+                }
+            }
+            if (do_epi) E(acc, cur, wr, wc, fr, fq);
+            S.done(cur); }
         if (!has_next) break;
 #pragma unroll
         for (int a = 0; a < 2; ++a)
@@ -212,7 +264,7 @@
                 for (int m = 0; m < 4; ++m)
 #pragma unroll
                     for (int n = 0; n < 2; ++n) acc[a][b][m][n] = (f32x4){0.f, 0.f, 0.f, 0.f};
-        cur = nxt; cA = nA; cB = nB; ++ui;
+        cur = nxt; cA = nA; cB = nB; nt = nnt; ++ui;
         if constexpr (ALIGN_EPI) { if (wr == 1) PG8_BAR; }
     }
     PG8_WAIT_V(0);
@@ -280,7 +332,10 @@
 constexpr size_t WS_PROJ = 172 * MiB;
 constexpr size_t WS_MIX = 564 * MiB;
 constexpr size_t WS_HB = 696 * MiB;
-constexpr size_t WS_END = 1220 * MiB;
+constexpr size_t WS_QKVP = 1220 * MiB;
+constexpr size_t WS_PART = 1510 * MiB;
+constexpr size_t WS_CNT = 39 * MiB;
+constexpr size_t WS_END = 1574 * MiB;
 static_assert(WS_XB + (size_t)M * D * 2 <= WS_PROJ && WS_PROJ + (size_t)M * NIN * 2 <= WS_MIX && WS_MIX + (size_t)M * D * 2 <= WS_HB && WS_HB + (size_t)M * FF * 2 <= WS_END, "d_ws map");
 static_assert(WS_ST1 + (size_t)M * 64 <= WS_ST2 && WS_ST2 + (size_t)M * 64 <= WS_LSE && WS_LSE + (size_t)M * 48 <= WS_XB, "d_ws map 2");
 
@@ -314,8 +369,8 @@
     int tid, lane, wave, vcu, G;
     const float *xp, *xs, *c0, *c1, *c2, *sconv, *g_attn, *w_in, *conv_w, *w_out, *g_mlp, *w_up, *w_down, *g_fin;
     float* out;
-    bf16 *Win_t, *Wout_t, *Wup_t, *Wdn_t, *XB, *PROJ, *MIX, *HB;
-    float *RSTD0, *ST1, *ST2, *LSE;
+    bf16 *Win_t, *Wout_t, *Wup_t, *Wdn_t, *XB, *PROJ, *MIX, *HB, *QKVP;
+    float *RSTD0, *ST1, *ST2, *LSE, *PART; unsigned* CNT;
 };
 
 __device__ __forceinline__ void p0_transpose_item(const float* W, const float* gk, int K, int N, bf16* WT, LAS float* scr, int item, int lane) {
@@ -331,6 +386,7 @@
     asm volatile("s_waitcnt lgkmcnt(0)" ::: "memory");
 }
 __device__ __forceinline__ void p0_prologue(Frame& F) {
+    if (blockIdx.x == 0) for (int i = F.tid; i < 2048; i += NWAVES * 64) F.CNT[i] = 0u;
     LAS float* scr = (LAS float*)(F.lds + F.wave * 16384);
     const int gw = F.vcu * NWAVES + F.wave, NGW = F.G * NWAVES;
     constexpr int I_IN = (D / 64) * (NIN / 32), I_O = (D / 64) * (D / 32), I_UP = (D / 64) * (FF / 32), I_DN = (FF / 64) * (D / 32);
@@ -376,14 +432,13 @@
 
 __device__ __forceinline__ void prompt_tile(const rsrc_t rp, bf16* __restrict__ mixed, float* __restrict__ lse, LAS unsigned char* wl, int b, int g, int h, int r, int j, int lane) {
     const int a = lane & 31, hi = lane >> 5, s = 2 * g, qs = 32 * j, rowb = b * TP, colq = g * 256 + h * 64, l8 = lane >> 3, c8 = lane & 7;
-    constexpr int RB = NIN * 2;
-    const int vo = (rowb + (l8 << s) + r) * RB + colq * 2 + c8 * 16;
+    const int L = TP >> s, vo = lane * 16;
+    const int bq = (((g * 4 + h) * 8 + b) * TP + r * L + qs) * 128, bk = bq + 3 * 4 * 8 * TP * 128 - 128 * 128, bv = bk + 3 * 4 * 8 * TP * 128;
     v4u qraw[4], kraw[20], va[12], vb[8];
 #pragma unroll
-    for (int i = 0; i < 4; ++i) qraw[i] = bld16(rp, vo, ((qs + 8 * i) << s) * RB);
-#pragma unroll
-    for (int i = 0; i < 20; ++i) { int ii = qs - 128 + 8 * i; ii = ii < 0 ? 0 : ii;
-        kraw[i] = bld16(rp, vo + 768 * 2, (ii << s) * RB); }
+    for (int i = 0; i < 4; ++i) qraw[i] = bld16(rp, vo, bq + i * 1024);
+#pragma unroll
+    for (int i = 0; i < 20; ++i) kraw[i] = bld16(rp, vo, bk + i * 1024);
     const int wsw = l8 * VP + ((c8 ^ l8) * 16), rsw = a * VP;
 #pragma unroll
     for (int i = 0; i < 4; ++i) *(LAS v4u*)(wl + 8 * i * VP + wsw) = qraw[i];
@@ -394,7 +449,7 @@
     for (int i = 0; i < 20; ++i) *(LAS v4u*)(wl + 8 * i * VP + wsw) = kraw[i];
     asm volatile("" ::: "memory");
 #pragma unroll
-    for (int i = 0; i < 12; ++i) { int ii = qs - 128 + 8 * i; ii = ii < 0 ? 0 : ii; va[i] = bld16(rp, vo + 1536 * 2, (ii << s) * RB); }
+    for (int i = 0; i < 12; ++i) va[i] = bld16(rp, vo, bv + i * 1024);
     f32x16 S[5];
 #pragma unroll
     for (int kb = 0; kb < 5; ++kb) { f32x16 acc = {};
@@ -420,7 +475,7 @@
         for (int st = 0; st < 2; ++st) { pw[kb][st].x = cvtpk(p[8 * st + 0], p[8 * st + 1]); pw[kb][st].y = cvtpk(p[8 * st + 2], p[8 * st + 3]); pw[kb][st].z = cvtpk(p[8 * st + 4], p[8 * st + 5]); pw[kb][st].w = cvtpk(p[8 * st + 6], p[8 * st + 7]); } }
     l += __shfl_xor(l, 32);
 #pragma unroll
-    for (int i = 0; i < 8; ++i) { int ii = qs - 32 + 8 * i; ii = ii < 0 ? 0 : ii; vb[i] = bld16(rp, vo + 1536 * 2, (ii << s) * RB); }
+    for (int i = 0; i < 8; ++i) vb[i] = bld16(rp, vo, bv + (12 + i) * 1024);
 #pragma unroll
     for (int i = 0; i < 12; ++i) *(LAS v4u*)(wl + (8 * i + l8) * VP + c8 * 16) = va[i];
     f32x16 o[2]; o[0] = f32x16{}; o[1] = f32x16{};
@@ -459,8 +514,8 @@
         return nw ? pv : cv; }
     return __builtin_bit_cast(f32x4, bld16(rc, ((b * W + idx) * 2 + sel) * 1024 + (h * 64 + 4 * c) * 4, 0));
 }
-__device__ __forceinline__ void sample_task(Frame& F, const rsrc_t rp, int task, const int lane) {
-    const int t = task & 7, h = (task >> 3) & 3, bg = task >> 5, g = bg % 3, b = bg / 3;
+__device__ __forceinline__ void sample_group(Frame& F, const rsrc_t rp, int b, int g, int h, int t, const int lane_in, f32x4& o_out, float& lse_out) {
+    int lane = lane_in; asm volatile("" : "+v"(lane));
     const int rg = lane >> 4, c = lane & 15;
     const int W = 128 << (2 * g), sh = 2 * g;
     const rsrc_t rc = mk_rsrc(pick3(g, F.c0, F.c1, F.c2));
@@ -468,13 +523,14 @@
     f32x4 q; { const v2u w = bld8(rp, qrow * (NIN * 2) + (g * 256 + h * 64 + 4 * c) * 2, 0); q = (f32x4){bflo(w.x), bfhi(w.x), bflo(w.y), bfhi(w.y)}; }
     f32x4 kv[33]; float sc[33];
 #pragma unroll
-    for (int i = 0; i < 33; ++i) { int j = 4 * i + rg; j = j > 128 ? 128 : j; kv[i] = kv_row(rc, rp, i < 2, W, b, W + t - (j << sh), 0, g, h, c); }
-#pragma unroll
-    for (int i = 0; i < 33; ++i) { float p = (kv[i][0] * q[0] + kv[i][1] * q[1]) + (kv[i][2] * q[2] + kv[i][3] * q[3]);
-        p += __shfl_xor(p, 1); p += __shfl_xor(p, 2); p += __shfl_xor(p, 4); p += __shfl_xor(p, 8);
-        sc[i] = (4 * i + rg) <= 128 ? p * C2 : -INFINITY; }
-#pragma unroll
-    for (int i = 0; i < 33; ++i) { int j = 4 * i + rg; j = j > 128 ? 128 : j; kv[i] = kv_row(rc, rp, i < 2, W, b, W + t - (j << sh), 1, g, h, c); }
+    for (int i0 = 0; i0 < 33; i0 += 33) {
+        asm volatile("" ::: "memory");
+#pragma unroll
+        for (int i = i0; i < i0 + 33 && i < 33; ++i) { int j = 4 * i + rg; j = j > 128 ? 128 : j; kv[i] = kv_row(rc, rp, i < 2, W, b, W + t - (j << sh), 0, g, h, c); }
+#pragma unroll
+        for (int i = i0; i < i0 + 33 && i < 33; ++i) { float p = (kv[i][0] * q[0] + kv[i][1] * q[1]) + (kv[i][2] * q[2] + kv[i][3] * q[3]);
+            p += __shfl_xor(p, 1); p += __shfl_xor(p, 2); p += __shfl_xor(p, 4); p += __shfl_xor(p, 8);
+            sc[i] = (4 * i + rg) <= 128 ? p * C2 : -INFINITY; } }
     float mx = sc[0];
 #pragma unroll
     for (int i = 1; i < 33; ++i) mx = fmaxf(mx, sc[i]);
@@ -485,12 +541,31 @@
     l += __shfl_xor(l, 16); l += __shfl_xor(l, 32);
     f32x4 o = {0.f, 0.f, 0.f, 0.f};
 #pragma unroll
-    for (int i = 0; i < 33; ++i) o += kv[i] * sc[i];
+    for (int i0 = 0; i0 < 33; i0 += 33) {
+        asm volatile("" ::: "memory");
+#pragma unroll
+        for (int i = i0; i < i0 + 33 && i < 33; ++i) { int j = 4 * i + rg; j = j > 128 ? 128 : j; kv[i] = kv_row(rc, rp, i < 2, W, b, W + t - (j << sh), 1, g, h, c); }
+#pragma unroll
+        for (int i = i0; i < i0 + 33 && i < 33; ++i) o += kv[i] * sc[i]; }
 #pragma unroll
     for (int e = 0; e < 4; ++e) { float v = o[e]; v += __shfl_xor(v, 16); v += __shfl_xor(v, 32); o[e] = v; }
     const float li = 1.0f / l;
-    if (rg == 0) { v2u w; w.x = cvtpk(o[0] * li, o[1] * li); w.y = cvtpk(o[2] * li, o[3] * li); *(v2u*)(F.MIX + (size_t)qrow * D + g * 256 + h * 64 + 4 * c) = w; }
-    if (lane == 0) F.LSE[(size_t)qrow * 12 + g * 4 + h] = mx + __builtin_amdgcn_logf(l);
+    o_out = o * li; lse_out = mx + __builtin_amdgcn_logf(l);
+}
+__device__ __forceinline__ void sample_task(Frame& F, const rsrc_t rp, LAS unsigned char* wl, int task, const int lane) {
+    const int t = task & 7, h = (task >> 3) & 3, b = task >> 5, rg = lane >> 4, c = lane & 15;
+#pragma unroll 1
+    for (int g = 0; g < 3; ++g) { f32x4 o; float ls; sample_group(F, rp, b, g, h, t, lane, o, ls);
+        *(LAS f32x4*)(wl + g * 1024 + lane * 16) = o; *(LAS float*)(wl + 3072 + g * 256 + lane * 4) = ls; }
+    f32x4 o0 = *(const LAS f32x4*)(wl + lane * 16), o1 = *(const LAS f32x4*)(wl + 1024 + lane * 16), o2 = *(const LAS f32x4*)(wl + 2048 + lane * 16);
+    const float l0 = *(const LAS float*)(wl + 3072 + lane * 4), l1 = *(const LAS float*)(wl + 3072 + 256 + lane * 4), l2 = *(const LAS float*)(wl + 3072 + 512 + lane * 4);
+    const float mx = fmaxf(l0, fmaxf(l1, l2)); const float e0 = __builtin_amdgcn_exp2f(l0 - mx), e1 = __builtin_amdgcn_exp2f(l1 - mx), e2 = __builtin_amdgcn_exp2f(l2 - mx);
+    const float inv = 1.0f / (e0 + e1 + e2);
+    o0 = o0 * (e0 * inv); o1 = o1 * (e1 * inv); o2 = o2 * (e2 * inv);
+    if (rg == 0) { bf16* op = F.MIX + (size_t)(MP + b * 8 + t) * D + h * 64 + 4 * c; v2u w;
+        w.x = cvtpk(o0[0], o0[1]); w.y = cvtpk(o0[2], o0[3]); *(v2u*)(op) = w;
+        w.x = cvtpk(o1[0], o1[1]); w.y = cvtpk(o1[2], o1[3]); *(v2u*)(op + 256) = w;
+        w.x = cvtpk(o2[0], o2[1]); w.y = cvtpk(o2[2], o2[3]); *(v2u*)(op + 512) = w; }
 }
 }
 
@@ -507,14 +582,31 @@
     const int lane_ = tid_ & 63;
     const int gt = F.vcu * (NWAVES * 64) + tid_, NGT = F.G * NWAVES * 64;
     const int gw = F.vcu * NWAVES + F.wave, NGW = F.G * NWAVES;
-    const att::rsrc_t rp = att::mk_rsrc(F.PROJ);
+    const att::rsrc_t rp = att::mk_rsrc(F.PROJ), rq = att::mk_rsrc(F.QKVP);
     if (mask & 1) { LAS unsigned char* wl = F.lds + F.wave * att::WTILE;
-      for (int T_ = gw; T_ < 8 * 12 * 256 * REP_A; T_ += NGW) { const int T = T_ % (8 * 12 * 256);
-        const int sub = T & 255, bgh = T >> 8, h = bgh & 3, g = (bgh >> 2) % 3, b = bgh / 12;
-        const int tpc = 256 >> (2 * g), r = sub / tpc, j = sub % tpc;
-        att::prompt_tile(rp, F.MIX, F.LSE, wl, b, g, h, r, j, lane_);
+      for (int su_ = F.vcu; su_ < 512 * REP_A; su_ += F.G) { const int su = su_ % 512, b = su >> 6, h = (su >> 4) & 3, rg = su & 15;
+#pragma unroll 1
+        for (int i = 0; i < 6; ++i) { const int k = F.wave + 8 * i, g = k >> 4, kk = k & 15, tpr = 16 >> (2 * g), r = kk / tpr, j = rg * tpr + kk % tpr;
+            att::prompt_tile(rq, F.MIX, F.LSE, wl, b, g, h, r, j, lane_); }
+        asm volatile("s_waitcnt vmcnt(0)" ::: "memory"); __syncthreads(); __builtin_amdgcn_fence(__ATOMIC_ACQUIRE, "workgroup");
+        const size_t row0 = (size_t)b * TP + rg * 512;
+#pragma unroll 1
+        for (int i0 = 0; i0 < 8; i0 += 4) { float ls[4][3]; v4u mw[4][3];
+#pragma unroll
+            for (int k = 0; k < 4; ++k) { const int it = tid_ + 512 * (i0 + k), ch = it & 7; const size_t row = row0 + (it >> 3);
+#pragma unroll
+                for (int g = 0; g < 3; ++g) { ls[k][g] = F.LSE[row * 12 + 4 * g + h]; mw[k][g] = *(const v4u*)(F.MIX + row * D + g * 256 + h * 64 + 8 * ch); } }
+#pragma unroll
+            for (int k = 0; k < 4; ++k) { const int it = tid_ + 512 * (i0 + k), ch = it & 7; const size_t row = row0 + (it >> 3);
+                const float mx = fmaxf(ls[k][0], fmaxf(ls[k][1], ls[k][2])); const float e0 = __builtin_amdgcn_exp2f(ls[k][0] - mx), e1 = __builtin_amdgcn_exp2f(ls[k][1] - mx), e2 = __builtin_amdgcn_exp2f(ls[k][2] - mx);
+                const float inv = 1.0f / (e0 + e1 + e2); const float al[3] = {e0 * inv, e1 * inv, e2 * inv};
+#pragma unroll
+                for (int g = 0; g < 3; ++g) { float f[8]; unpack8(mw[k][g], f);
+                    v4u o; o.x = att::cvtpk(f[0] * al[g], f[1] * al[g]); o.y = att::cvtpk(f[2] * al[g], f[3] * al[g]); o.z = att::cvtpk(f[4] * al[g], f[5] * al[g]); o.w = att::cvtpk(f[6] * al[g], f[7] * al[g]);
+                    *(v4u*)(F.MIX + row * D + g * 256 + h * 64 + 8 * ch) = o; } }
+        }
       } }
-    if (mask & 2) for (int task = gw; task < 128 * 12 * 8 * REP_B; task += NGW) att::sample_task(F, rp, task % (128 * 12 * 8), lane_);
+    if (mask & 2) for (int task = gw; task < 128 * 4 * 8 * REP_B; task += NGW) att::sample_task(F, rp, F.lds + F.wave * att::WTILE, task % (128 * 4 * 8), lane_);
     if (mask & 4) for (int it_ = gt; it_ < (M / 4) * 32 * REP_C; it_ += NGT) { const int it = it_ % ((M / 4) * 32);
         const int ch = it & 31, row0 = (it >> 5) * 4; const bool smp = row0 >= MP;
         const int t0 = smp ? ((row0 - MP) & 7) : (row0 & (TP - 1)), b = smp ? ((row0 - MP) >> 3) : (row0 >> 13);
@@ -543,7 +635,8 @@
           for (int it0 = gt; it0 < NK; it0 += 4 * NGT) { v4u w[4];
 #pragma unroll
             for (int k = 0; k < 4; ++k) { const int it = it0 + k * NGT; if (it < NK) { const int ch = it & 31, sel = (it >> 5) & 1, br = it >> 6, rr = br % W, b = br / W;
-                w[k] = *(const v4u*)(F.PROJ + ((size_t)b * TP + TP - W + rr) * NIN + 768 + sel * 768 + g * 256 + 8 * ch); } }
+                const int t = TP - W + rr, sh = 2 * g, prow = (t & ((1 << sh) - 1)) * (TP >> sh) + (t >> sh);
+                w[k] = *(const v4u*)(F.QKVP + ((size_t)(((((1 + sel) * 3 + g) * 4 + (ch >> 3)) * 8 + b) * TP + prow)) * 64 + 8 * (ch & 7)); } }
 #pragma unroll
             for (int k = 0; k < 4; ++k) { const int it = it0 + k * NGT; if (it < NK) { float f[8]; unpack8(w[k], f);
                 float* o = dst + (size_t)it * 8; *(f32x4*)o = (f32x4){f[0], f[1], f[2], f[3]}; *(f32x4*)(o + 4) = (f32x4){f[4], f[5], f[6], f[7]}; } } } }
@@ -556,24 +649,6 @@
         float* o = F.out + O_CVP + (size_t)it * 8; *(f32x4*)o = (f32x4){u[0], u[1], u[2], u[3]}; *(f32x4*)(o + 4) = (f32x4){u[4], u[5], u[6], u[7]}; }
     for (int it = gt; it < 128 * 2 * 32; it += NGT) { const int ch = it & 31, j = (it >> 5) & 1, b = it >> 6; float u[8]; conv_u(F.PROJ, (size_t)MP + b * 8 + 6 + j, ch, u);
         float* o = F.out + O_CVS + (size_t)it * 8; *(f32x4*)o = (f32x4){u[0], u[1], u[2], u[3]}; *(f32x4*)(o + 4) = (f32x4){u[4], u[5], u[6], u[7]}; }
-}
-__device__ __forceinline__ void p2b_alpha(Frame& F) {
-    const int gt = F.vcu * (NWAVES * 64) + F.tid, NGT = F.G * NWAVES * 64; constexpr int NIT = M * 32;
-    for (int it0 = gt; it0 < NIT; it0 += 4 * NGT) {
-        float ls[4][3]; v4u mw[4][3];
-#pragma unroll
-        for (int k = 0; k < 4; ++k) { const int it = it0 + k * NGT; if (it < NIT) { const int row = it >> 5, h = (it >> 3) & 3, ch = it & 7;
-#pragma unroll
-            for (int g = 0; g < 3; ++g) { ls[k][g] = F.LSE[(size_t)row * 12 + 4 * g + h]; mw[k][g] = *(const v4u*)(F.MIX + (size_t)row * D + g * 256 + h * 64 + 8 * ch); } } }
-#pragma unroll
-        for (int k = 0; k < 4; ++k) { const int it = it0 + k * NGT; if (it < NIT) { const int row = it >> 5, h = (it >> 3) & 3, ch = it & 7;
-            const float mx = fmaxf(ls[k][0], fmaxf(ls[k][1], ls[k][2])); const float e0 = __builtin_amdgcn_exp2f(ls[k][0] - mx), e1 = __builtin_amdgcn_exp2f(ls[k][1] - mx), e2 = __builtin_amdgcn_exp2f(ls[k][2] - mx);
-            const float inv = 1.0f / (e0 + e1 + e2); const float al[3] = {e0 * inv, e1 * inv, e2 * inv};
-#pragma unroll
-            for (int g = 0; g < 3; ++g) { float f[8]; unpack8(mw[k][g], f);
-                v4u o; o.x = att::cvtpk(f[0] * al[g], f[1] * al[g]); o.y = att::cvtpk(f[2] * al[g], f[3] * al[g]); o.z = att::cvtpk(f[4] * al[g], f[5] * al[g]); o.w = att::cvtpk(f[6] * al[g], f[7] * al[g]);
-                *(v4u*)(F.MIX + (size_t)row * D + g * 256 + h * 64 + 8 * ch) = o; } } }
-    }
 }
 __device__ __forceinline__ void p6_final(Frame& F) {
     const int gw = F.vcu * NWAVES + F.wave, NGW = F.G * NWAVES;
@@ -608,8 +683,8 @@
     F.xp = args.in[0]; F.xs = args.in[1]; F.c0 = args.in[2]; F.c1 = args.in[3]; F.c2 = args.in[4]; F.sconv = args.in[5]; F.g_attn = args.in[6]; F.w_in = args.in[7];
     F.conv_w = args.in[8]; F.w_out = args.in[9]; F.g_mlp = args.in[10]; F.w_up = args.in[11]; F.w_down = args.in[12]; F.g_fin = args.in[13]; F.out = args.out;
     F.Win_t = (bf16*)(ws + WS_WIN); F.Wout_t = (bf16*)(ws + WS_WOUT); F.Wup_t = (bf16*)(ws + WS_WUP); F.Wdn_t = (bf16*)(ws + WS_WDN);
-    F.XB = (bf16*)(ws + WS_XB); F.PROJ = (bf16*)(ws + WS_PROJ); F.MIX = (bf16*)(ws + WS_MIX); F.HB = (bf16*)(ws + WS_HB);
-    F.RSTD0 = (float*)(ws + WS_RSTD0); F.ST1 = (float*)(ws + WS_ST1); F.ST2 = (float*)(ws + WS_ST2); F.LSE = (float*)(ws + WS_LSE);
+    F.XB = (bf16*)(ws + WS_XB); F.PROJ = (bf16*)(ws + WS_PROJ); F.MIX = (bf16*)(ws + WS_MIX); F.HB = (bf16*)(ws + WS_HB); F.QKVP = (bf16*)(ws + WS_QKVP);
+    F.RSTD0 = (float*)(ws + WS_RSTD0); F.ST1 = (float*)(ws + WS_ST1); F.ST2 = (float*)(ws + WS_ST2); F.LSE = (float*)(ws + WS_LSE); F.PART = (float*)(ws + WS_PART); F.CNT = (unsigned*)(ws + WS_CNT);
     const int lo = args.ph_lo, hi = args.ph_hi;
 #define IN(k) (lo <= (k) && (k) < hi)
 #define SEAM(k) do { if (IN(k) && IN((k) + 1)) grid.sync(); } while (0)
@@ -617,30 +692,27 @@
     if (IN(0)) { p0_prologue(F); if (PROBE_REP == 0) p0_prologue(F); }
     SEAM(0);
     if (IN(1)) {
-        pg8::Gemm g{F.XB, F.Win_t, M, NIN, D}; pg8::StaticOrder S; S.init(M, NIN, F.G, (int)blockIdx.x);
-        pg8::EpiScaleBf16<0> E{F.PROJ, NIN, F.RSTD0, EPS, pg8::CopyJob{F.c0, F.c1, F.c2, F.out + O_KVS0, F.out + O_KVS1, F.out + O_KVS2, 0}};
+        pg8::Gemm g{F.XB, F.Win_t, M, NIN, D, F.PART, F.CNT}; pg8::StaticOrder S; S.init(M, NIN, F.G, (int)blockIdx.x, 1);
+        pg8::EpiScaleBf16<0> E{F.PROJ, NIN, F.RSTD0, EPS, pg8::CopyJob{F.c0, F.c1, F.c2, F.out + O_KVS0, F.out + O_KVS1, F.out + O_KVS2, 0}, F.QKVP, MP};
         pg8::gemm_phase<pg8::EpiScaleBf16<0>, pg8::StaticOrder, PG8_ALIGN, PG8_SP2>(F.lds, g, S, E);
-        if (PROBE_REP == 1) { __syncthreads(); pg8::gemm_phase<pg8::EpiScaleBf16<0>, pg8::StaticOrder, PG8_ALIGN, PG8_SP2>(F.lds, g, S, E); }
     }
     SEAM(1);
     if (IN(2)) p2_mixers(F, 15);
     SEAM(2);
-    if (IN(3)) p2b_alpha(F);
-    SEAM(3);
     if (IN(4)) {
-        pg8::Gemm g{F.MIX, F.Wout_t, M, D, D}; pg8::StaticOrder S; S.init(M, D, F.G, (int)blockIdx.x);
+        pg8::Gemm g{F.MIX, F.Wout_t, M, D, D, F.PART, F.CNT + 512}; pg8::StaticOrder S; S.init(M, D, F.G, (int)blockIdx.x, 1);
         pg8::EpiRes<true> E{F.xp, F.xs, MP, F.out, F.XB, F.ST1};
         pg8::gemm_phase<pg8::EpiRes<true>, pg8::StaticOrder, PG8_ALIGN, PG8_SP2>(F.lds, g, S, E);
     }
     SEAM(4);
     if (IN(5)) {
-        pg8::Gemm g{F.XB, F.Wup_t, M, FF, D}; pg8::StaticOrder S; S.init(M, FF, F.G, (int)blockIdx.x);
-        pg8::EpiScaleBf16<1> E{F.HB, FF, F.ST1, EPS, pg8::CopyJob{F.c0, F.c1, F.c2, F.out + O_KVS0, F.out + O_KVS1, F.out + O_KVS2, (M / 256) * (NIN / 256)}};
+        pg8::Gemm g{F.XB, F.Wup_t, M, FF, D, F.PART, F.CNT + 1024}; pg8::StaticOrder S; S.init(M, FF, F.G, (int)blockIdx.x, 1);
+        pg8::EpiScaleBf16<1> E{F.HB, FF, F.ST1, EPS, pg8::CopyJob{F.c0, F.c1, F.c2, F.out + O_KVS0, F.out + O_KVS1, F.out + O_KVS2, (M / 256) * (NIN / 256)}, nullptr, 0};
         pg8::gemm_phase<pg8::EpiScaleBf16<1>, pg8::StaticOrder, PG8_ALIGN, PG8_SP2>(F.lds, g, S, E);
     }
     SEAM(5);
     if (IN(6)) {
-        pg8::Gemm g{F.HB, F.Wdn_t, M, D, FF}; pg8::StaticOrder S; S.init(M, D, F.G, (int)blockIdx.x);
+        pg8::Gemm g{F.HB, F.Wdn_t, M, D, FF, F.PART, F.CNT + 1536}; pg8::StaticOrder S; S.init(M, D, F.G, (int)blockIdx.x, 1);
         pg8::EpiRes<false> E{F.out, F.out, 1 << 30, F.out, nullptr, F.ST2};
         pg8::gemm_phase<pg8::EpiRes<false>, pg8::StaticOrder, PG8_ALIGN, PG8_SP2>(F.lds, g, S, E);
     }
```
